# Optimization experiments

Hardware: AMD Instinct MI355X
Metric: run time of the kernel (lower is better)

## Reference

```python
"""Hybrid chunk-causal streaming encoder: one inference step for two request groups.

Each of the DEPTH layers (shared weights for both groups) computes, with post-LayerNorm and
DeepNorm residual scaling x <- LN(ALPHA * x + f(x)):
  1. macaron half-step SwiGLU FFN:      x <- LN1(ALPHA*x + 0.5*FFN1(x))
  2. parallel token mixers on the same normalised x, one combined input projection whose columns
     hold [MLA q-latent | MLA kv-latent | MLA rotary key | band q | band k | band v | gate_a | gate_b]:
       A: multi-head latent attention (low-rank KV latent + decoupled rotary key), block-causal chunk mask
       B: chunked attention over the own chunk + 8 previous chunks with a learned clipped relative bias
     merged as sigmoid(gate_a)*(A @ w_proj_a) + sigmoid(gate_b)*(B @ w_proj_b), then @ w_out;
     x <- LN2(ALPHA*x + mix)
  3. macaron half-step SwiGLU FFN:      x <- LN3(ALPHA*x + 0.5*FFN2(x))

Inputs:
  x_prompt        (BATCH, SEQ, D_MODEL)      first SEQ frames of new streams, positions 0..SEQ-1
  x_sample        (DEC_BATCH, DEC_SEQ, D_MODEL) next frames of running streams, positions PAST_LEN..
  cache_mla_ckv   (DEPTH, DEC_BATCH, PAST_LEN, KV_LORA)   normalised KV latent rows
  cache_mla_krope (DEPTH, DEC_BATCH, PAST_LEN, ROPE_DIM)  rotated decoupled key rows
  cache_band_k    (DEPTH, DEC_BATCH, min(BAND_WINDOW, PAST_LEN), H_B, D_B) newest band keys
  cache_band_v    (DEPTH, DEC_BATCH, min(BAND_WINDOW, PAST_LEN), H_B, D_B) newest band values
  then the stacked per-layer weights (leading dim DEPTH).

Output tuple:
  y_prompt             (BATCH, SEQ, D_MODEL)
  y_sample             (DEC_BATCH, DEC_SEQ, D_MODEL)
  new_mla_ckv_prompt   (DEPTH, BATCH, SEQ, KV_LORA)
  new_mla_krope_prompt (DEPTH, BATCH, SEQ, ROPE_DIM)
  new_band_k_prompt    (DEPTH, BATCH, min(BAND_WINDOW, SEQ), H_B, D_B)
  new_band_v_prompt    (DEPTH, BATCH, min(BAND_WINDOW, SEQ), H_B, D_B)
  new_mla_ckv_sample   (DEPTH, DEC_BATCH, DEC_SEQ, KV_LORA)
  new_mla_krope_sample (DEPTH, DEC_BATCH, DEC_SEQ, ROPE_DIM)
  new_band_k_sample    (DEPTH, DEC_BATCH, DEC_SEQ, H_B, D_B)
  new_band_v_sample    (DEPTH, DEC_BATCH, DEC_SEQ, H_B, D_B)
"""
import functools
import jax, jax.numpy as jnp
from jax import lax

D_MODEL = 1024
BATCH = 16
SEQ = 2048
DEPTH = 4
DEC_BATCH = 8
DEC_SEQ = 64
PAST_LEN = 4096

CHUNK = 64
H_A = 8
Q_LORA = 768
KV_LORA = 256
NOPE_DIM = 64
ROPE_DIM = 32
V_DIM = 64
ROPE_BASE = 10000.0
MLA_SCALE = (NOPE_DIM + ROPE_DIM) ** -0.5
MLA_Q_BLOCK = 128
H_B = 8
D_B = 64
LEFT_CHUNKS = 8
BAND_WINDOW = LEFT_CHUNKS * CHUNK
MAX_REL = 128
BAND_SCALE = D_B ** -0.5
D_FF = 2816
ALPHA = (2 * DEPTH) ** 0.25
BETA = (8 * DEPTH) ** -0.25
NORM_EPS = 1e-5
NEG_INF = -1e30
IN_COLS = Q_LORA + KV_LORA + ROPE_DIM + 3 * H_B * D_B + 2 * D_MODEL
IN_SPLITS = (Q_LORA,
             Q_LORA + KV_LORA,
             Q_LORA + KV_LORA + ROPE_DIM,
             Q_LORA + KV_LORA + ROPE_DIM + H_B * D_B,
             Q_LORA + KV_LORA + ROPE_DIM + 2 * H_B * D_B,
             Q_LORA + KV_LORA + ROPE_DIM + 3 * H_B * D_B,
             Q_LORA + KV_LORA + ROPE_DIM + 3 * H_B * D_B + D_MODEL)


def layer_norm(x, g, b):
    xf = x.astype(jnp.float32)
    mu = jnp.mean(xf, axis=-1, keepdims=True)
    var = jnp.mean(jnp.square(xf - mu), axis=-1, keepdims=True)
    return ((xf - mu) * lax.rsqrt(var + NORM_EPS) * g + b).astype(x.dtype)


def rms_norm(x, g):
    xf = x.astype(jnp.float32)
    return (xf * lax.rsqrt(jnp.mean(jnp.square(xf), -1, keepdims=True) + NORM_EPS) * g).astype(x.dtype)


def rope(x, pos):
    half = ROPE_DIM // 2
    inv = ROPE_BASE ** (-jnp.arange(half, dtype=jnp.float32) / half)
    ang = pos.astype(jnp.float32)[:, None] * inv[None, :]
    cos = jnp.cos(ang)[None, :, None, :]
    sin = jnp.sin(ang)[None, :, None, :]
    x1 = x[..., :half].astype(jnp.float32)
    x2 = x[..., half:].astype(jnp.float32)
    return jnp.concatenate([x1 * cos - x2 * sin, x2 * cos + x1 * sin], axis=-1).astype(x.dtype)


def swiglu(x, w1, w2):
    a, g = jnp.split(x @ w1, 2, axis=-1)
    return (jax.nn.silu(a) * g) @ w2


def rel_bias_lookup(table, rel):
    return table[:, jnp.clip(rel, -MAX_REL, MAX_REL) + MAX_REL].astype(jnp.float32)


def mla_prompt(q_abs, q_rope, ckv, kr):
    B, S = ckv.shape[:2]
    nb = S // MLA_Q_BLOCK
    key_chunk = jnp.arange(S, dtype=jnp.int32) // CHUNK

    def block(args):
        qa, qr, qpos = args
        s = (jnp.einsum('bqhc,bkc->bhqk', qa, ckv) + jnp.einsum('bqhr,bkr->bhqk', qr, kr)).astype(jnp.float32) * MLA_SCALE
        mask = key_chunk[None, :] <= (qpos // CHUNK)[:, None]
        s = jnp.where(mask[None, None], s, NEG_INF)
        p = jax.nn.softmax(s, axis=-1).astype(ckv.dtype)
        return jnp.einsum('bhqk,bkc->bqhc', p, ckv)

    to_blocks = lambda t: jnp.moveaxis(t.reshape(B, nb, MLA_Q_BLOCK, *t.shape[2:]), 1, 0)
    qpos = jnp.arange(S, dtype=jnp.int32).reshape(nb, MLA_Q_BLOCK)
    o = lax.map(block, (to_blocks(q_abs), to_blocks(q_rope), qpos))
    return jnp.moveaxis(o, 0, 1).reshape(B, S, H_A, KV_LORA)


def mla_sample(q_abs, q_rope, ckv, kr, cache_ckv, cache_kr):
    keys_c = jnp.concatenate([cache_ckv.astype(ckv.dtype), ckv], axis=1)
    keys_r = jnp.concatenate([cache_kr.astype(kr.dtype), kr], axis=1)
    s = (jnp.einsum('bqhc,bkc->bhqk', q_abs, keys_c) + jnp.einsum('bqhr,bkr->bhqk', q_rope, keys_r)).astype(jnp.float32) * MLA_SCALE
    p = jax.nn.softmax(s, axis=-1).astype(ckv.dtype)
    return jnp.einsum('bhqk,bkc->bqhc', p, keys_c)


def band_prompt(qb, kb, vb, rel_bias):
    B, S = qb.shape[:2]
    nc = S // CHUNK
    L = LEFT_CHUNKS

    def band(t):
        tp = jnp.pad(t, ((0, 0), (L * CHUNK, 0), (0, 0), (0, 0))).reshape(B, nc + L, CHUNK, H_B, D_B)
        return jnp.concatenate([tp[:, j:j + nc] for j in range(L + 1)], axis=2)

    k_band, v_band = band(kb), band(vb)
    qc = qb.reshape(B, nc, CHUNK, H_B, D_B)
    slot = jnp.arange((L + 1) * CHUNK, dtype=jnp.int32)
    rel = L * CHUNK + jnp.arange(CHUNK, dtype=jnp.int32)[:, None] - slot[None, :]
    bias = rel_bias_lookup(rel_bias, rel)
    valid = (jnp.arange(nc, dtype=jnp.int32)[:, None] - L + slot[None, :] // CHUNK) >= 0
    s = jnp.einsum('bcqhd,bckhd->bchqk', qc, k_band).astype(jnp.float32) * BAND_SCALE + bias[None, None]
    s = jnp.where(valid[None, :, None, None, :], s, NEG_INF)
    p = jax.nn.softmax(s, axis=-1).astype(qb.dtype)
    return jnp.einsum('bchqk,bckhd->bcqhd', p, v_band).reshape(B, S, H_B * D_B)


def band_sample(qb, kb, vb, rel_bias, cache_k, cache_v):
    B, T = qb.shape[:2]
    R = cache_k.shape[1]
    k = jnp.concatenate([cache_k.astype(kb.dtype), kb], axis=1)
    v = jnp.concatenate([cache_v.astype(vb.dtype), vb], axis=1)
    q_pos = R + jnp.arange(T, dtype=jnp.int32)
    k_pos = jnp.arange(R + T, dtype=jnp.int32)
    bias = rel_bias_lookup(rel_bias, q_pos[:, None] - k_pos[None, :])
    s = jnp.einsum('bqhd,bkhd->bhqk', qb, k).astype(jnp.float32) * BAND_SCALE + bias[None]
    p = jax.nn.softmax(s, axis=-1).astype(qb.dtype)
    return jnp.einsum('bhqk,bkhd->bqhd', p, v).reshape(B, T, H_B * D_B)


def trunk_layer(x, pos, mla_fn, band_fn, w):
    (ln1_g, ln1_b, f1_w1, f1_w2, w_in, q_g, w_uq, kv_g, w_uk, w_uv, rel_bias,
     w_pa, w_pb, w_out, ln2_g, ln2_b, f2_w1, f2_w2, ln3_g, ln3_b) = w
    B, S = x.shape[:2]
    x = layer_norm(ALPHA * x + 0.5 * swiglu(x, f1_w1, f1_w2), ln1_g, ln1_b)
    z = x @ w_in
    q_lat, ckv_raw, kr_raw, qb, kb, vb, g_a, g_b = jnp.split(z, IN_SPLITS, axis=-1)
    q = (rms_norm(q_lat, q_g) @ w_uq).reshape(B, S, H_A, NOPE_DIM + ROPE_DIM)
    q_rope = rope(q[..., NOPE_DIM:], pos)
    q_abs = jnp.einsum('bshn,chn->bshc', q[..., :NOPE_DIM], w_uk.reshape(KV_LORA, H_A, NOPE_DIM))
    ckv = rms_norm(ckv_raw, kv_g)
    kr = rope(kr_raw[:, :, None, :], pos)[:, :, 0, :]
    o_lat = mla_fn(q_abs, q_rope, ckv, kr)
    o_a = jnp.einsum('bshc,chv->bshv', o_lat, w_uv.reshape(KV_LORA, H_A, V_DIM)).reshape(B, S, H_A * V_DIM)
    qb = qb.reshape(B, S, H_B, D_B)
    kb = kb.reshape(B, S, H_B, D_B)
    vb = vb.reshape(B, S, H_B, D_B)
    o_b = band_fn(qb, kb, vb, rel_bias)
    mix = (jax.nn.sigmoid(g_a) * (o_a @ w_pa) + jax.nn.sigmoid(g_b) * (o_b @ w_pb)) @ w_out
    x = layer_norm(ALPHA * x + mix, ln2_g, ln2_b)
    x = layer_norm(ALPHA * x + 0.5 * swiglu(x, f2_w1, f2_w2), ln3_g, ln3_b)
    return x, ckv, kr, kb, vb


def setup_inputs(seed: int = 0) -> dict:
    key = jax.random.key(seed)
    ks = iter(jax.random.split(key, 32))

    def nrm(shape, scale):
        return scale * jax.random.normal(next(ks), shape, jnp.float32)

    def gain(shape):
        return 1.0 + nrm(shape, 0.02)

    L, D = DEPTH, D_MODEL
    band_rows = min(BAND_WINDOW, PAST_LEN)
    return {
        "x_prompt": nrm((BATCH, SEQ, D), 1.0),
        "x_sample": nrm((DEC_BATCH, DEC_SEQ, D), 1.0),
        "cache_mla_ckv": nrm((L, DEC_BATCH, PAST_LEN, KV_LORA), 1.0),
        "cache_mla_krope": nrm((L, DEC_BATCH, PAST_LEN, ROPE_DIM), 1.0),
        "cache_band_k": nrm((L, DEC_BATCH, band_rows, H_B, D_B), 1.0),
        "cache_band_v": nrm((L, DEC_BATCH, band_rows, H_B, D_B), 1.0),
        "ln1_g": gain((L, D)),
        "ln1_b": nrm((L, D), 0.02),
        "ffn1_w1": nrm((L, D, 2 * D_FF), D ** -0.5),
        "ffn1_w2": nrm((L, D_FF, D), BETA * D_FF ** -0.5),
        "w_in": nrm((L, D, IN_COLS), D ** -0.5),
        "mla_q_norm_g": gain((L, Q_LORA)),
        "mla_w_uq": nrm((L, Q_LORA, H_A * (NOPE_DIM + ROPE_DIM)), Q_LORA ** -0.5),
        "mla_kv_norm_g": gain((L, KV_LORA)),
        "mla_w_uk": nrm((L, KV_LORA, H_A * NOPE_DIM), KV_LORA ** -0.5),
        "mla_w_uv": nrm((L, KV_LORA, H_A * V_DIM), KV_LORA ** -0.5),
        "band_rel_bias": nrm((L, H_B, 2 * MAX_REL + 1), 0.5),
        "w_proj_a": nrm((L, H_A * V_DIM, D), (H_A * V_DIM) ** -0.5),
        "w_proj_b": nrm((L, H_B * D_B, D), (H_B * D_B) ** -0.5),
        "w_out": nrm((L, D, D), BETA * D ** -0.5),
        "ln2_g": gain((L, D)),
        "ln2_b": nrm((L, D), 0.02),
        "ffn2_w1": nrm((L, D, 2 * D_FF), D ** -0.5),
        "ffn2_w2": nrm((L, D_FF, D), BETA * D_FF ** -0.5),
        "ln3_g": gain((L, D)),
        "ln3_b": nrm((L, D), 0.02),
    }


def reference(x_prompt, x_sample, cache_mla_ckv, cache_mla_krope, cache_band_k, cache_band_v,
              ln1_g, ln1_b, ffn1_w1, ffn1_w2, w_in, mla_q_norm_g, mla_w_uq, mla_kv_norm_g,
              mla_w_uk, mla_w_uv, band_rel_bias, w_proj_a, w_proj_b, w_out,
              ln2_g, ln2_b, ffn2_w1, ffn2_w2, ln3_g, ln3_b):
    S = x_prompt.shape[1]
    T = x_sample.shape[1]
    past = cache_mla_ckv.shape[2]
    pos_p = jnp.arange(S, dtype=jnp.int32)
    pos_s = past + jnp.arange(T, dtype=jnp.int32)
    band_rows_p = min(BAND_WINDOW, S)
    xp, xs = x_prompt, x_sample
    ckv_p, kr_p, kb_p, vb_p = [], [], [], []
    ckv_s, kr_s, kb_s, vb_s = [], [], [], []
    for l in range(DEPTH):
        w = (ln1_g[l], ln1_b[l], ffn1_w1[l], ffn1_w2[l], w_in[l], mla_q_norm_g[l], mla_w_uq[l],
             mla_kv_norm_g[l], mla_w_uk[l], mla_w_uv[l], band_rel_bias[l], w_proj_a[l], w_proj_b[l],
             w_out[l], ln2_g[l], ln2_b[l], ffn2_w1[l], ffn2_w2[l], ln3_g[l], ln3_b[l])
        xp, c, r, k, v = trunk_layer(xp, pos_p, mla_prompt, band_prompt, w)
        ckv_p.append(c)
        kr_p.append(r)
        kb_p.append(k[:, S - band_rows_p:])
        vb_p.append(v[:, S - band_rows_p:])
        xs, c, r, k, v = trunk_layer(
            xs, pos_s,
            functools.partial(mla_sample, cache_ckv=cache_mla_ckv[l], cache_kr=cache_mla_krope[l]),
            functools.partial(band_sample, cache_k=cache_band_k[l], cache_v=cache_band_v[l]),
            w)
        ckv_s.append(c)
        kr_s.append(r)
        kb_s.append(k)
        vb_s.append(v)
    return (xp, xs,
            jnp.stack(ckv_p), jnp.stack(kr_p), jnp.stack(kb_p), jnp.stack(vb_p),
            jnp.stack(ckv_s), jnp.stack(kr_s), jnp.stack(kb_s), jnp.stack(vb_s))
```

## Files before the change

kernel.hip:

```cpp
#include <hip/hip_runtime.h>
#include <hip/hip_cooperative_groups.h>
#include <cstdio>
#include <cstdint>
namespace cg = cooperative_groups;
namespace pg8 {
#define PG8_LAS __attribute__((address_space(3)))
typedef unsigned short bf16_t;
typedef short bf16x8 __attribute__((ext_vector_type(8)));
typedef float f32x4 __attribute__((ext_vector_type(4)));
typedef unsigned u32x4 __attribute__((ext_vector_type(4)));
constexpr int BM = 256, BK = 64, HALF = 128, HTB = HALF * BK * 2  , STAGE_BYTES = 8 * HTB, NXCD = 8, WGM = 8;

__host__ __device__ __forceinline__ int lds_byte(int r, int c) { const int st = (r >> 4) * 2 + (c >> 5), rr = r & 15, cc = c & 31, ob = rr * 64 + cc * 2; return st * 1024 + (ob ^ (((ob >> 9) & 1) << 5)); }
__host__ __device__ __forceinline__ void stage_rc(int b, int& R, int& C) { const int st = b / 1024, sb = b % 1024, swz = sb ^ (((sb >> 9) & 1) << 5); R = (st >> 1) * 16 + swz / 64; C = (st & 1) * 32 + (swz % 64) / 2; }
__host__ __device__ __forceinline__ int perm32(int rho) { const int n = rho >> 4, i = rho & 15; return 8 * (i >> 2) + 4 * n + (i & 3); }

struct Unit { int pm, pn; };
struct Gemm { const bf16_t* A; const bf16_t* Bt; int M, N, K; };

struct StaticOrder {
    int nM, nN, nwg, G, c;
    __host__ __device__ void init(int M, int N, int G_, int c_) { nM = M / BM; nN = N / BM; nwg = nM * nN; G = G_; c = c_; }
    __host__ __device__ bool next(int i, Unit& u) const {
        const long L = (long)i * G + c; if (L >= nwg) return false;
        int wgid = (int)L; { const int q = nwg / NXCD, r = nwg % NXCD, xcd = wgid % NXCD, off = wgid / NXCD; wgid = (xcd < r ? xcd * (q + 1) : r * (q + 1) + (xcd - r) * q) + off; }
        const int nig = WGM * nN, gid = wgid / nig, fm = gid * WGM, gsz = (nM - fm) < WGM ? (nM - fm) : WGM;
        u.pm = fm + ((wgid % nig) % gsz); u.pn = (wgid % nig) / gsz; return true;
    }
    __device__ __forceinline__ void a_ready(const Unit&) const {}
    __device__ __forceinline__ void done(const Unit&) const {}
};

__device__ __forceinline__ unsigned cvt_pk_bf16(float lo, float hi) { unsigned r; asm volatile("v_cvt_pk_bf16_f32 %0, %1, %2" : "=v"(r) : "v"(lo), "v"(hi)); return r; }
typedef float f32x2 __attribute__((ext_vector_type(2)));
template <class Epi, class Sched, bool ALIGN_EPI = false, bool SP2 = false>
__device__ __forceinline__ void gemm_phase(PG8_LAS unsigned char* lds, const Gemm g, const Sched& S, const Epi& E) {
    int tid_ = threadIdx.x; asm volatile("" : "+v"(tid_)); const int tid = tid_, wid = __builtin_amdgcn_readfirstlane(tid >> 6), lane = tid & 63, wr = wid >> 2, wc = wid & 3, fr = lane & 15, fq = lane >> 4;
    int K_ = g.K; asm volatile("" : "+s"(K_)); const int K = K_, nt = K / BK;
    unsigned voffA[2], voffB[2];
#pragma unroll
    for (int i = 0; i < 2; ++i) { int R, C; stage_rc(tid * 16 + i * 8192, R, C); const int Rb = Epi::PERM ? ((R & ~31) + perm32(R & 31)) : R;
        voffA[i] = (unsigned)(R * K + C) * 2u; voffB[i] = (unsigned)(Rb * K + C) * 2u; }
    const size_t kstep = (size_t)(BK * 2);
    const size_t hstep = (size_t)HALF * K * 2;
    const size_t tstep = 2 * hstep;
    const unsigned ldsw = (unsigned)wid * 1024u;
    const int aoff = lds_byte(wr * 64 + fr, fq * 8), boff = lds_byte(wc * 32 + fr, fq * 8);
#define PG8_SA(b, h) (((b) * 2 + (h)) * HTB)
#define PG8_SB(b, h) ((4 + (b) * 2 + (h)) * HTB)
#define PG8_STAGE(bufoff, gbase, voff) do { _Pragma("unroll") for (int _i = 0; _i < 2; ++_i) \
        __builtin_amdgcn_global_load_lds((const unsigned*)((const char*)(gbase) + (voff)[_i]), (PG8_LAS unsigned*)(lds + (bufoff) + ldsw + _i * 8192), 16, 0, 0); } while (0)
#define PG8_LDA(dst, b, h) do { _Pragma("unroll") for (int m = 0; m < 4; ++m) _Pragma("unroll") for (int k = 0; k < 2; ++k) dst[m][k] = *(const PG8_LAS bf16x8*)(lds + PG8_SA(b, h) + aoff + m * 2048 + k * 1024); } while (0)
#define PG8_LDB(dst, b, h) do { _Pragma("unroll") for (int n = 0; n < 2; ++n) _Pragma("unroll") for (int k = 0; k < 2; ++k) dst[n][k] = *(const PG8_LAS bf16x8*)(lds + PG8_SB(b, h) + boff + n * 2048 + k * 1024); } while (0)
#define PG8_MMA(ai, bj, At, Bt) do { __builtin_amdgcn_s_setprio(1); _Pragma("unroll") for (int m = 0; m < 4; ++m) _Pragma("unroll") for (int n = 0; n < 2; ++n) _Pragma("unroll") for (int k = 0; k < 2; ++k) \
        acc[ai][bj][m][n] = __builtin_amdgcn_mfma_f32_16x16x32_bf16(Bt[n][k], At[m][k], acc[ai][bj][m][n], 0, 0, 0); __builtin_amdgcn_s_setprio(0); } while (0)
#define PG8_WAIT_V(n) asm volatile("s_waitcnt vmcnt(" #n ")" ::: "memory")
#define PG8_WAIT_L(n) asm volatile("s_waitcnt lgkmcnt(" #n ")" ::: "memory")
#define PG8_BAR __builtin_amdgcn_s_barrier()
#define PG8_SCHED __builtin_amdgcn_sched_barrier(0)
    Unit cur, nxt; int ui = 0;
    if (!S.next(0, cur)) return;
    f32x4 acc[2][2][4][2];
#pragma unroll
    for (int a = 0; a < 2; ++a)
#pragma unroll
        for (int b = 0; b < 2; ++b)
#pragma unroll
            for (int m = 0; m < 4; ++m)
#pragma unroll
                for (int n = 0; n < 2; ++n) acc[a][b][m][n] = (f32x4){0.f, 0.f, 0.f, 0.f};
    bf16x8 At[4][2], B0[2][2], B1[2][2];
    const char* cA = (const char*)g.A + (size_t)cur.pm * tstep; const char* cB = (const char*)g.Bt + (size_t)cur.pn * tstep;
    S.a_ready(cur);
    if constexpr (SP2) {
        PG8_STAGE(PG8_SB(0, 0), cB, voffB); PG8_STAGE(PG8_SB(0, 1), cB + hstep, voffB); PG8_STAGE(PG8_SA(0, 0), cA, voffA); PG8_STAGE(PG8_SA(0, 1), cA + hstep, voffA);
        if (wr == 1) PG8_BAR;
        PG8_WAIT_V(2); PG8_BAR;
        PG8_STAGE(PG8_SB(1, 0), cB + kstep, voffB); PG8_STAGE(PG8_SA(1, 0), cA + kstep, voffA); PG8_STAGE(PG8_SB(1, 1), cB + hstep + kstep, voffB);
        PG8_WAIT_V(6); PG8_BAR;
    } else {
        PG8_STAGE(PG8_SB(0, 0), cB, voffB); PG8_STAGE(PG8_SA(0, 0), cA, voffA); PG8_STAGE(PG8_SB(0, 1), cB + hstep, voffB); PG8_STAGE(PG8_SA(0, 1), cA + hstep, voffA);
        if (wr == 1) PG8_BAR;
        PG8_WAIT_V(4); PG8_BAR;
        PG8_STAGE(PG8_SB(1, 0), cB + kstep, voffB); PG8_STAGE(PG8_SA(1, 0), cA + kstep, voffA); PG8_STAGE(PG8_SB(1, 1), cB + hstep + kstep, voffB);
        PG8_WAIT_V(6); PG8_BAR;
    }
    for (;;) {
        const bool has_next = S.next(ui + 1, nxt);
        const char* nA = has_next ? (const char*)g.A + (size_t)nxt.pm * tstep : cA; const char* nB = has_next ? (const char*)g.Bt + (size_t)nxt.pn * tstep : cB;
        for (int t = 0; t < nt; t += 2) {
            const bool last = (t == nt - 2);
            const char* a1 = cA + (size_t)(t + 1) * kstep;
            const char* a2 = last ? nA : cA + (size_t)(t + 2) * kstep; const char* b2 = last ? nB : cB + (size_t)(t + 2) * kstep;
            const char* a3 = a2 + kstep; const char* b3 = b2 + kstep;
            if (last && has_next) S.a_ready(nxt);
            if constexpr (SP2) {
            PG8_LDB(B0, 0, 0); PG8_LDB(B1, 0, 1); PG8_SCHED; PG8_LDA(At, 0, 0); PG8_STAGE(PG8_SA(1, 1), a1 + hstep, voffA);
            PG8_WAIT_V(8); PG8_WAIT_L(0); PG8_BAR; PG8_MMA(0, 0, At, B0); PG8_MMA(0, 1, At, B1); PG8_BAR; PG8_SCHED;
            PG8_LDA(At, 0, 1); PG8_STAGE(PG8_SB(0, 0), b2, voffB); PG8_STAGE(PG8_SB(0, 1), b2 + hstep, voffB); PG8_STAGE(PG8_SA(0, 0), a2, voffA);
            PG8_WAIT_V(8); PG8_WAIT_L(0); PG8_BAR; PG8_MMA(1, 0, At, B0); PG8_MMA(1, 1, At, B1); PG8_BAR; PG8_SCHED;
            PG8_LDB(B0, 1, 0); PG8_LDB(B1, 1, 1); PG8_SCHED; PG8_LDA(At, 1, 0); PG8_STAGE(PG8_SA(0, 1), a2 + hstep, voffA);
            PG8_WAIT_V(8); PG8_WAIT_L(0); PG8_BAR; PG8_MMA(0, 0, At, B0); PG8_MMA(0, 1, At, B1); PG8_BAR; PG8_SCHED;
            PG8_LDA(At, 1, 1); PG8_STAGE(PG8_SB(1, 0), b3, voffB); PG8_STAGE(PG8_SB(1, 1), b3 + hstep, voffB); PG8_STAGE(PG8_SA(1, 0), a3, voffA);
            PG8_WAIT_V(8); PG8_WAIT_L(0); PG8_BAR; PG8_MMA(1, 0, At, B0); PG8_MMA(1, 1, At, B1); PG8_BAR; PG8_SCHED;
            } else {
            PG8_LDB(B0, 0, 0); PG8_SCHED; PG8_LDA(At, 0, 0); PG8_STAGE(PG8_SA(1, 1), a1 + hstep, voffA);
            PG8_WAIT_L(8); PG8_BAR; PG8_WAIT_L(0); PG8_MMA(0, 0, At, B0); PG8_BAR; PG8_SCHED;
            PG8_LDB(B1, 0, 1); PG8_STAGE(PG8_SB(0, 0), b2, voffB);
            PG8_BAR; PG8_WAIT_L(0); PG8_MMA(0, 1, At, B1); PG8_BAR;
            PG8_LDA(At, 0, 1); PG8_STAGE(PG8_SA(0, 0), a2, voffA);
            PG8_BAR; PG8_WAIT_L(0); PG8_MMA(1, 0, At, B0); PG8_BAR; PG8_SCHED;
            PG8_STAGE(PG8_SB(0, 1), b2 + hstep, voffB);
            PG8_WAIT_V(6); PG8_BAR; PG8_MMA(1, 1, At, B1); PG8_BAR;
            PG8_LDB(B0, 1, 0); PG8_SCHED; PG8_LDA(At, 1, 0); PG8_STAGE(PG8_SA(0, 1), a2 + hstep, voffA);
            PG8_WAIT_L(8); PG8_BAR; PG8_WAIT_L(0); PG8_MMA(0, 0, At, B0); PG8_BAR; PG8_SCHED;
            PG8_LDB(B1, 1, 1); PG8_STAGE(PG8_SB(1, 0), b3, voffB);
            PG8_BAR; PG8_WAIT_L(0); PG8_MMA(0, 1, At, B1); PG8_BAR;
            PG8_LDA(At, 1, 1); PG8_STAGE(PG8_SA(1, 0), a3, voffA);
            PG8_BAR; PG8_WAIT_L(0); PG8_MMA(1, 0, At, B0); PG8_BAR; PG8_SCHED;
            PG8_STAGE(PG8_SB(1, 1), b3 + hstep, voffB);
            PG8_WAIT_V(6); PG8_BAR; PG8_MMA(1, 1, At, B1); PG8_BAR;
            }
        }
        if constexpr (ALIGN_EPI) { if (wr == 0) PG8_BAR; }
        if constexpr (!Epi::AFTER_DRAIN) { E(acc, cur, wr, wc, fr, fq); S.done(cur); }
        if (!has_next) break;
#pragma unroll
        for (int a = 0; a < 2; ++a)
#pragma unroll
            for (int b = 0; b < 2; ++b)
#pragma unroll
                for (int m = 0; m < 4; ++m)
#pragma unroll
                    for (int n = 0; n < 2; ++n) acc[a][b][m][n] = (f32x4){0.f, 0.f, 0.f, 0.f};
        cur = nxt; cA = nA; cB = nB; ++ui;
        if constexpr (ALIGN_EPI) { if (wr == 1) PG8_BAR; }
    }
    PG8_WAIT_V(0);
    if constexpr (!ALIGN_EPI) { if (wr == 0) PG8_BAR; }
    PG8_BAR;
    if constexpr (Epi::AFTER_DRAIN) { E.fused(acc, cur, wr, wc, fr, fq, lds, wid, lane); S.done(cur); }
#undef PG8_SA
#undef PG8_SB
#undef PG8_STAGE
#undef PG8_LDA
#undef PG8_LDB
#undef PG8_MMA
#undef PG8_WAIT_V
#undef PG8_WAIT_L
#undef PG8_BAR
#undef PG8_SCHED
}
}

#define LAS __attribute__((address_space(3)))
typedef unsigned short bf16_t;
typedef short bf16x8 __attribute__((ext_vector_type(8)));
typedef short s16x4 __attribute__((ext_vector_type(4)));
typedef float f32x4 __attribute__((ext_vector_type(4)));
typedef float f32x16 __attribute__((ext_vector_type(16)));
typedef unsigned u32x4 __attribute__((ext_vector_type(4)));
typedef unsigned u32x2 __attribute__((ext_vector_type(2)));

constexpr int DEPTH = 4, MP = 32768, MS = 512, M = MP + MS, MC = 32768, MALL = M + MC;
constexpr int D = 1024, DFF = 2816, NIN = 4864, INC = 4640, MB = M + 4096;
constexpr float ALPHA = 1.681792830507429f, LOG2E = 1.4426950408889634f, EPS = 1e-5f;
constexpr float QS_MLA = 0.14724444602590306f, QS_BAND = 0.18033688011112042f;
__device__ const double INVREV[16] = {0.15915494309189535, 0.08949940160889101, 0.050329212104487035, 0.0283021958306234, 0.015915494309189534, 0.008949940160889102,
    0.005032921210448704, 0.00283021958306234, 0.0015915494309189536, 0.0008949940160889102, 0.0005032921210448703, 0.00028302195830623395, 0.00015915494309189535,
    8.949940160889102e-05, 5.0329212104487035e-05, 2.8302195830623396e-05};

constexpr size_t O_Y = 0, O_CKV_P = (size_t)M * D, O_KR_P = O_CKV_P + (size_t)DEPTH * MP * 256, O_BK_P = O_KR_P + (size_t)DEPTH * MP * 32,
    O_BV_P = O_BK_P + (size_t)DEPTH * 16 * 512 * 512, O_CKV_S = O_BV_P + (size_t)DEPTH * 16 * 512 * 512, O_KR_S = O_CKV_S + (size_t)DEPTH * MS * 256,
    O_BK_S = O_KR_S + (size_t)DEPTH * MS * 32, O_BV_S = O_BK_S + (size_t)DEPTH * MS * 512, O_END = O_BV_S + (size_t)DEPTH * MS * 512;

constexpr size_t al256(size_t x) { return (x + 255) & ~(size_t)255; }
constexpr size_t WS_CTL = 0, WS_SSQQ = 1u << 20, WS_SSQC = 3u << 20, WS_W = 4u << 20;
constexpr size_t SZ_W1 = (size_t)5632 * 1024 * 2, SZ_W2 = (size_t)1024 * 2816 * 2, SZ_WIN = (size_t)NIN * 1024 * 2, SZ_WUQ = (size_t)768 * 768 * 2, SZ_WUKV = (size_t)1024 * 256 * 2,
    SZ_WP = (size_t)1024 * 512 * 2, SZ_WO = (size_t)1024 * 1024 * 2;
constexpr size_t WS_W1A = WS_W, WS_W2A = WS_W1A + SZ_W1, WS_W1B = WS_W2A + SZ_W2, WS_W2B = WS_W1B + SZ_W1, WS_WIN = WS_W2B + SZ_W2, WS_WUQ = WS_WIN + SZ_WIN,
    WS_WUKV = WS_WUQ + SZ_WUQ, WS_WPA = WS_WUKV + SZ_WUKV, WS_WPB = WS_WPA + SZ_WP, WS_WOUT = WS_WPB + SZ_WP, WS_WEND = WS_WOUT + SZ_WO;
constexpr size_t WS_XB = al256(WS_WEND), WS_ZQ = WS_XB + (size_t)M * D * 2  , WS_CKVB = WS_ZQ + (size_t)M * 768 * 2, WS_KR = WS_CKVB + (size_t)MALL * 256 * 2,
    WS_QB = WS_KR + (size_t)MALL * 32 * 2, WS_KB = WS_QB + (size_t)M * 512 * 2, WS_VB = WS_KB + (size_t)MB * 512 * 2, WS_KNV = WS_VB + (size_t)MB * 512 * 2,
    WS_OB = WS_KNV + (size_t)MALL * 1024 * 2, WS_H = WS_OB + (size_t)M * 512 * 2, WS_GA = WS_H, WS_GB = WS_GA + (size_t)M * D * 2, WS_Q = WS_GB + (size_t)M * D * 2,
    WS_END = WS_H + (size_t)M * DFF * 2;
static_assert(WS_Q + (size_t)M * 768 * 2 == WS_END, "H overlays GA|GB|Q exactly");

__device__ __forceinline__ unsigned cvtpk(float lo, float hi) { typedef float f2 __attribute__((ext_vector_type(2))); typedef __bf16 b2 __attribute__((ext_vector_type(2)));
    f2 v = {lo, hi}; b2 b = __builtin_convertvector(v, b2); return __builtin_bit_cast(unsigned, b); }
__device__ __forceinline__ u32x4 pack8(f32x4 a, f32x4 b) { u32x4 w; w.x = cvtpk(a[0], a[1]); w.y = cvtpk(a[2], a[3]); w.z = cvtpk(b[0], b[1]); w.w = cvtpk(b[2], b[3]); return w; }
__device__ __forceinline__ float bf2f(unsigned short h) { return __uint_as_float((unsigned)h << 16); }
__device__ __forceinline__ float sigmoidf_(float x) { return __builtin_amdgcn_rcpf(1.f + __expf(-x)); }
__device__ __forceinline__ int row_pos(int m) { return m < MP ? (m & 2047) : 4096 + ((m - MP) & 63); }
__device__ __forceinline__ void rope_cs(int pos, int i, float& c, float& s) { double rev = (double)pos * INVREV[i]; rev -= floor(rev); const float r = (float)rev; s = __builtin_amdgcn_sinf(r); c = __builtin_amdgcn_cosf(r); }

using pg8::Unit;
#define EPI_ARGS const f32x4 (&acc)[2][2][4][2], const Unit& u, int wr, int wc, int fr, int fq
#define FOR_AI_M _Pragma("unroll") for (int ai = 0; ai < 2; ++ai) _Pragma("unroll") for (int m = 0; m < 4; ++m)

struct EpiSwiglu { static constexpr bool PERM = true, AFTER_DRAIN = false; bf16_t* H;
    __device__ __forceinline__ void operator()(EPI_ARGS) const {
        const int row0 = u.pm * 256 + wr * 64 + fr, col0 = u.pn * 128 + wc * 32 + 8 * fq;
        FOR_AI_M { const int row = row0 + ai * 128 + m * 16; f32x4 h0, h1;
#pragma unroll
            for (int i = 0; i < 4; ++i) { const float a = acc[ai][0][m][0][i], b = acc[ai][0][m][1][i]; h0[i] = a * sigmoidf_(a) * acc[ai][1][m][0][i]; h1[i] = b * sigmoidf_(b) * acc[ai][1][m][1][i]; }
            *(u32x4*)(H + (size_t)row * DFF + col0) = pack8(h0, h1); }
    } };
struct EpiResid { static constexpr bool PERM = true, AFTER_DRAIN = false; float* X; float s;
    __device__ __forceinline__ void operator()(EPI_ARGS) const {
        const int row0 = u.pm * 256 + wr * 64 + fr, col0 = u.pn * 256 + wc * 32 + 8 * fq;
        FOR_AI_M { float* xp = X + (size_t)(row0 + ai * 128 + m * 16) * D + col0;
#pragma unroll
            for (int bj = 0; bj < 2; ++bj)
#pragma unroll
                for (int n = 0; n < 2; ++n) { f32x4* p = (f32x4*)(xp + bj * 128 + 4 * n); *p = *p * ALPHA + acc[ai][bj][m][n] * s; } }
    } };
struct EpiPlain { static constexpr bool PERM = true, AFTER_DRAIN = false; bf16_t* O; int ldc;
    __device__ __forceinline__ void operator()(EPI_ARGS) const {
        const int row0 = u.pm * 256 + wr * 64 + fr, col0 = u.pn * 256 + wc * 32 + 8 * fq;
        FOR_AI_M { bf16_t* op = O + (size_t)(row0 + ai * 128 + m * 16) * ldc + col0;
#pragma unroll
            for (int bj = 0; bj < 2; ++bj) *(u32x4*)(op + bj * 128) = pack8(acc[ai][bj][m][0], acc[ai][bj][m][1]); }
    } };
template <int MODE> struct EpiGate { static constexpr bool PERM = true, AFTER_DRAIN = false; bf16_t* T; const bf16_t* G;
    __device__ __forceinline__ void operator()(EPI_ARGS) const {
        const int row0 = u.pm * 256 + wr * 64 + fr, col0 = u.pn * 256 + wc * 32 + 8 * fq;
        FOR_AI_M { const size_t off = (size_t)(row0 + ai * 128 + m * 16) * D + col0;
#pragma unroll
            for (int bj = 0; bj < 2; ++bj) { const bf16x8 t = *(const bf16x8*)(T + off + bj * 128); f32x4 r0, r1;
                if (MODE == 0) {
#pragma unroll
                    for (int i = 0; i < 4; ++i) { r0[i] = bf2f((unsigned short)t[i]) * acc[ai][bj][m][0][i]; r1[i] = bf2f((unsigned short)t[4 + i]) * acc[ai][bj][m][1][i]; }
                } else { const bf16x8 g = *(const bf16x8*)(G + off + bj * 128);
#pragma unroll
                    for (int i = 0; i < 4; ++i) { r0[i] = bf2f((unsigned short)t[i]) + bf2f((unsigned short)g[i]) * acc[ai][bj][m][0][i]; r1[i] = bf2f((unsigned short)t[4 + i]) + bf2f((unsigned short)g[4 + i]) * acc[ai][bj][m][1][i]; }
                }
                *(u32x4*)(T + off + bj * 128) = pack8(r0, r1); } }
    } };
struct EpiWin { static constexpr bool PERM = true, AFTER_DRAIN = false;
    bf16_t *ZQ, *KR, *QB, *KB, *VB, *GA, *GB; float *ssq_q, *ssq_c, *out; int layer;
    __device__ __forceinline__ void operator()(EPI_ARGS) const {
        const int pn = u.pn, row0 = u.pm * 256 + wr * 64 + fr, cw = wc * 32 + 8 * fq;
        const bool samp = u.pm >= 128;
        if (pn < 3) {
            FOR_AI_M { const int row = row0 + ai * 128 + m * 16; float ss = 0.f;
#pragma unroll
                for (int bj = 0; bj < 2; ++bj) { const f32x4 a = acc[ai][bj][m][0], b = acc[ai][bj][m][1]; ss += (a[0] * a[0] + a[1] * a[1]) + (a[2] * a[2] + a[3] * a[3]) + (b[0] * b[0] + b[1] * b[1]) + (b[2] * b[2] + b[3] * b[3]);
                    *(u32x4*)(ZQ + (size_t)row * 768 + pn * 256 + bj * 128 + cw) = pack8(a, b); }
                ss += __shfl_xor(ss, 16); ss += __shfl_xor(ss, 32);
                if (fq == 0) ssq_q[(size_t)row * 12 + pn * 4 + wc] = ss; }
        } else if (pn == 3) {
            FOR_AI_M { const int row = row0 + ai * 128 + m * 16; float ss = 0.f;
                float* op = samp ? out + O_CKV_S + ((size_t)layer * MS + (row - MP)) * 256 : out + O_CKV_P + ((size_t)layer * MP + row) * 256;
#pragma unroll
                for (int bj = 0; bj < 2; ++bj) { const f32x4 a = acc[ai][bj][m][0], b = acc[ai][bj][m][1]; ss += (a[0] * a[0] + a[1] * a[1]) + (a[2] * a[2] + a[3] * a[3]) + (b[0] * b[0] + b[1] * b[1]) + (b[2] * b[2] + b[3] * b[3]);
                    *(f32x4*)(op + bj * 128 + cw) = a; *(f32x4*)(op + bj * 128 + cw + 4) = b; }
                ss += __shfl_xor(ss, 16); ss += __shfl_xor(ss, 32);
                if (fq == 0) ssq_c[(size_t)row * 4 + wc] = ss; }
        } else if (pn == 4) {
            if (wc == 0) {
                FOR_AI_M { const int row = row0 + ai * 128 + m * 16, pos = row_pos(row);
                    float* op = samp ? out + O_KR_S + ((size_t)layer * MS + (row - MP)) * 32 : out + O_KR_P + ((size_t)layer * MP + row) * 32;
                    const f32x4 a = acc[ai][0][m][0], b = acc[ai][0][m][1]; const float v[8] = {a[0], a[1], a[2], a[3], b[0], b[1], b[2], b[3]}; float r[8];
#pragma unroll
                    for (int j = 0; j < 4; ++j) { const int i = 4 * fq + j; float c, s; rope_cs(pos, i, c, s); const float x1 = v[2 * j], x2 = v[2 * j + 1];
                        r[2 * j] = x1 * c - x2 * s; r[2 * j + 1] = x2 * c + x1 * s; op[i] = r[2 * j]; op[16 + i] = r[2 * j + 1]; }
                    *(u32x4*)(KR + (size_t)row * 32 + 8 * fq) = pack8((f32x4){r[0], r[1], r[2], r[3]}, (f32x4){r[4], r[5], r[6], r[7]}); }
            }
        } else if (pn < 7) {
            FOR_AI_M { const int row = row0 + ai * 128 + m * 16;
#pragma unroll
                for (int bj = 0; bj < 2; ++bj) *(u32x4*)(QB + (size_t)row * 512 + (pn - 5) * 256 + bj * 128 + cw) = pack8(acc[ai][bj][m][0] * QS_BAND, acc[ai][bj][m][1] * QS_BAND); }
        } else if (pn < 11) {
            const bool isv = pn >= 9; bf16_t* B = isv ? VB : KB; const int c0 = ((pn - 7) & 1) * 256 + cw;
            const bool wout = samp || ((u.pm & 7) >= 6);
            FOR_AI_M { const int row = row0 + ai * 128 + m * 16;
                float* op = samp ? out + (isv ? O_BV_S : O_BK_S) + ((size_t)layer * MS + (row - MP)) * 512
                                 : out + (isv ? O_BV_P : O_BK_P) + (((size_t)layer * 16 + (row >> 11)) * 512 + ((row & 2047) - 1536)) * 512;
#pragma unroll
                for (int bj = 0; bj < 2; ++bj) { const f32x4 a = acc[ai][bj][m][0], b = acc[ai][bj][m][1];
                    *(u32x4*)(B + (size_t)row * 512 + c0 + bj * 128) = pack8(a, b);
                    if (wout) { *(f32x4*)(op + c0 + bj * 128) = a; *(f32x4*)(op + c0 + bj * 128 + 4) = b; } } }
        } else {
            bf16_t* G = pn < 15 ? GA : GB; const int c0 = ((pn - 11) & 3) * 256 + cw;
            FOR_AI_M { const int row = row0 + ai * 128 + m * 16;
#pragma unroll
                for (int bj = 0; bj < 2; ++bj) { f32x4 a = acc[ai][bj][m][0], b = acc[ai][bj][m][1];
#pragma unroll
                    for (int i = 0; i < 4; ++i) { a[i] = sigmoidf_(a[i]); b[i] = sigmoidf_(b[i]); }
                    *(u32x4*)(G + (size_t)row * D + c0 + bj * 128) = pack8(a, b); } }
        }
    } };
struct EpiQ { static constexpr bool PERM = true, AFTER_DRAIN = false; bf16_t* Q; const float* ssq_q;
    __device__ __forceinline__ void operator()(EPI_ARGS) const {
        const int row0 = u.pm * 256 + wr * 64 + fr, col0 = u.pn * 256 + wc * 32 + 8 * fq;
        FOR_AI_M { const int row = row0 + ai * 128 + m * 16; const f32x4* sp = (const f32x4*)(ssq_q + (size_t)row * 12);
            const f32x4 s0 = sp[0], s1 = sp[1], s2 = sp[2];
            const float ss = ((s0[0] + s0[1]) + (s0[2] + s0[3])) + ((s1[0] + s1[1]) + (s1[2] + s1[3])) + ((s2[0] + s2[1]) + (s2[2] + s2[3]));
            const float sc = QS_MLA * __builtin_amdgcn_rsqf(ss * (1.0f / 768.0f) + EPS);
#pragma unroll
            for (int bj = 0; bj < 2; ++bj) { f32x4 a = acc[ai][bj][m][0] * sc, b = acc[ai][bj][m][1] * sc;
                const int cb = 8 * u.pn + 4 * bj + wc;
                if (cb % 3 == 2) { const int pos = row_pos(row); const float v[8] = {a[0], a[1], a[2], a[3], b[0], b[1], b[2], b[3]}; float r[8];
#pragma unroll
                    for (int j = 0; j < 4; ++j) { float c, s; rope_cs(pos, 4 * fq + j, c, s); r[2 * j] = v[2 * j] * c - v[2 * j + 1] * s; r[2 * j + 1] = v[2 * j + 1] * c + v[2 * j] * s; }
                    a = (f32x4){r[0], r[1], r[2], r[3]}; b = (f32x4){r[4], r[5], r[6], r[7]}; }
                *(u32x4*)(Q + (size_t)row * 768 + col0 + bj * 128) = pack8(a, b); } }
    } };

#define LDS_WAIT() asm volatile("s_waitcnt lgkmcnt(0)" ::: "memory")
__device__ __forceinline__ void t_item(const float* src, int ldn, int K, int k0, int cbase, bool ilv, const float* kscale, bf16_t* dst, int n0, LAS float* scr, int lane) {
    const int c = lane & 7;
    if (cbase < 0) {
#pragma unroll
        for (int j = 0; j < 4; ++j) { const int n = (lane >> 3) + 8 * j; *(u32x4*)(dst + (size_t)(n0 + n) * K + k0 + 8 * c) = (u32x4){0u, 0u, 0u, 0u}; }
        return;
    }
#pragma unroll 8
    for (int i = 0; i < 32; ++i) { const int kk = 2 * i + (lane >> 5); float v = src[(size_t)(k0 + kk) * ldn + cbase + (lane & 31)]; if (kscale) v *= kscale[k0 + kk]; scr[kk * 33 + (lane & 31)] = v; }
    LDS_WAIT(); asm volatile("" ::: "memory");
#pragma unroll
    for (int j = 0; j < 4; ++j) { const int n = (lane >> 3) + 8 * j; const int sc = ilv ? ((n >> 1) + 16 * (n & 1)) : n; const LAS float* s = scr + (8 * c) * 33 + sc;
        u32x4 o; o.x = cvtpk(s[0 * 33], s[1 * 33]); o.y = cvtpk(s[2 * 33], s[3 * 33]); o.z = cvtpk(s[4 * 33], s[5 * 33]); o.w = cvtpk(s[6 * 33], s[7 * 33]);
        *(u32x4*)(dst + (size_t)(n0 + n) * K + k0 + 8 * c) = o; }
    LDS_WAIT(); asm volatile("" ::: "memory");
}
struct Params { const float* in[26]; float* out; unsigned char* ws; };

__device__ __forceinline__ void convert_phase(const Params& P, int l, LAS unsigned char* lds, int G) {
    int tid_ = threadIdx.x; asm volatile("" : "+v"(tid_)); const int tid = tid_, lane = tid & 63, wave = tid >> 6;
    LAS float* scr = (LAS float*)(lds + wave * 8448);
    const int gw = blockIdx.x * 8 + wave, NGW = G * 8;
    unsigned char* ws = P.ws;
    constexpr int I_W1 = 16 * 176, I_W2 = 44 * 32, I_WIN = 16 * 152, I_WUQ = 12 * 24, I_WUK = 4 * 16, I_WP = 8 * 32, I_WO = 16 * 32;
    constexpr int NITEMS = 2 * (I_W1 + I_W2) + I_WIN + I_WUQ + 2 * I_WUK + 2 * I_WP + I_WO;
    for (int it = gw; it < NITEMS; it += NGW) {
        int r = it;
#pragma unroll
        for (int f = 0; f < 2; ++f) {
            if (r >= 0 && r < I_W1) { const int kb = r / 176, nb = r % 176, n0 = nb * 32, t = n0 >> 8, j = n0 & 255; const int cb = j < 128 ? 128 * t + j : DFF + 128 * t + (j - 128);
                t_item(P.in[f ? 22 : 8] + (size_t)l * 1024 * 5632, 5632, 1024, kb * 64, cb, false, nullptr, (bf16_t*)(ws + (f ? WS_W1B : WS_W1A)), n0, scr, lane); r = -1; }
            if (r >= 0) r -= I_W1;
            if (r >= 0 && r < I_W2) { const int kb = r / 32, nb = r % 32;
                t_item(P.in[f ? 23 : 9] + (size_t)l * 2816 * 1024, 1024, 2816, kb * 64, nb * 32, false, nullptr, (bf16_t*)(ws + (f ? WS_W2B : WS_W2A)), nb * 32, scr, lane); r = -1; }
            if (r >= 0) r -= I_W2;
        }
        if (r < 0) continue;
        if (r < I_WIN) { const int kb = r / 152, nb = r % 152, n0 = nb * 32; int cb; bool il = false;
            if (n0 < 1024) cb = n0; else if (n0 == 1024) { cb = 1024; il = true; } else if (n0 < 1280) cb = -1; else cb = n0 - 1280 + 1056;
            t_item(P.in[10] + (size_t)l * 1024 * INC, INC, 1024, kb * 64, cb, il, nullptr, (bf16_t*)(ws + WS_WIN), n0, scr, lane); continue; } r -= I_WIN;
        if (r < I_WUQ) { const int kb = r / 24, nb = r % 24;
            t_item(P.in[12] + (size_t)l * 768 * 768, 768, 768, kb * 64, nb * 32, (nb % 3) == 2, P.in[11] + l * 768, (bf16_t*)(ws + WS_WUQ), nb * 32, scr, lane); continue; } r -= I_WUQ;
        if (r < I_WUK) { const int kb = r / 16, nb = r % 16; t_item(P.in[14] + (size_t)l * 256 * 512, 512, 256, kb * 64, nb * 32, false, nullptr, (bf16_t*)(ws + WS_WUKV), nb * 32, scr, lane); continue; } r -= I_WUK;
        if (r < I_WUK) { const int kb = r / 16, nb = r % 16; t_item(P.in[15] + (size_t)l * 256 * 512, 512, 256, kb * 64, nb * 32, false, nullptr, (bf16_t*)(ws + WS_WUKV), 512 + nb * 32, scr, lane); continue; } r -= I_WUK;
        if (r < I_WP) { const int kb = r / 32, nb = r % 32; t_item(P.in[17] + (size_t)l * 512 * 1024, 1024, 512, kb * 64, nb * 32, false, nullptr, (bf16_t*)(ws + WS_WPA), nb * 32, scr, lane); continue; } r -= I_WP;
        if (r < I_WP) { const int kb = r / 32, nb = r % 32; t_item(P.in[18] + (size_t)l * 512 * 1024, 1024, 512, kb * 64, nb * 32, false, nullptr, (bf16_t*)(ws + WS_WPB), nb * 32, scr, lane); continue; } r -= I_WP;
        { const int kb = r / 32, nb = r % 32; t_item(P.in[19] + (size_t)l * 1024 * 1024, 1024, 1024, kb * 64, nb * 32, false, nullptr, (bf16_t*)(ws + WS_WOUT), nb * 32, scr, lane); }
    }
    const size_t gt = (size_t)blockIdx.x * 512 + tid, NT = (size_t)G * 512;
    { const f32x4* s = (const f32x4*)(P.in[2] + (size_t)l * MC * 256); u32x2* d = (u32x2*)((bf16_t*)(ws + WS_CKVB) + (size_t)M * 256);
      for (size_t i = gt; i < (size_t)MC * 64; i += NT) { const f32x4 v = s[i]; d[i] = (u32x2){cvtpk(v[0], v[1]), cvtpk(v[2], v[3])}; } }
    { const f32x4* s = (const f32x4*)(P.in[4] + (size_t)l * 4096 * 512); u32x2* d = (u32x2*)((bf16_t*)(ws + WS_KB) + (size_t)M * 512);
      for (size_t i = gt; i < (size_t)4096 * 128; i += NT) { const f32x4 v = s[i]; d[i] = (u32x2){cvtpk(v[0], v[1]), cvtpk(v[2], v[3])}; } }
    { const f32x4* s = (const f32x4*)(P.in[5] + (size_t)l * 4096 * 512); u32x2* d = (u32x2*)((bf16_t*)(ws + WS_VB) + (size_t)M * 512);
      for (size_t i = gt; i < (size_t)4096 * 128; i += NT) { const f32x4 v = s[i]; d[i] = (u32x2){cvtpk(v[0], v[1]), cvtpk(v[2], v[3])}; } }
    { const float* s = P.in[3] + (size_t)l * MC * 32; bf16_t* d = (bf16_t*)(ws + WS_KR) + (size_t)M * 32;
      for (size_t i = gt; i < (size_t)MC * 4; i += NT) { const size_t row = i >> 2; const int c = (int)(i & 3); const f32x4 a = *(const f32x4*)(s + row * 32 + 4 * c), b = *(const f32x4*)(s + row * 32 + 16 + 4 * c);
          *(u32x4*)(d + row * 32 + 8 * c) = (u32x4){cvtpk(a[0], b[0]), cvtpk(a[1], b[1]), cvtpk(a[2], b[2]), cvtpk(a[3], b[3])}; } }
    if (l == 0) {
        f32x4* X = (f32x4*)P.out; u32x2* XB = (u32x2*)(ws + WS_XB); const f32x4* xp = (const f32x4*)P.in[0]; const f32x4* xs = (const f32x4*)P.in[1];
        for (size_t i = gt; i < (size_t)M * 256; i += NT) { const f32x4 v = i < (size_t)MP * 256 ? xp[i] : xs[i - (size_t)MP * 256]; X[i] = v; XB[i] = (u32x2){cvtpk(v[0], v[1]), cvtpk(v[2], v[3])}; }
    }
}

__device__ __forceinline__ float wave_sum(float v) {
#pragma unroll
    for (int o = 1; o < 64; o <<= 1) v += __shfl_xor(v, o);
    return v;
}
__device__ __forceinline__ void ln_phase(float* X, bf16_t* XB, const float* g, const float* b, int G) {
    int tid_ = threadIdx.x; asm volatile("" : "+v"(tid_)); const int lane = tid_ & 63, gw = blockIdx.x * 8 + (tid_ >> 6), NGW = G * 8;
    f32x4 gv[4], bv[4];
#pragma unroll
    for (int j = 0; j < 4; ++j) { gv[j] = ((const f32x4*)g)[lane + 64 * j]; bv[j] = ((const f32x4*)b)[lane + 64 * j]; }
    for (int m = gw; m < M; m += NGW) {
        f32x4* xr = (f32x4*)(X + (size_t)m * D) + lane; f32x4 v[4]; float s = 0.f;
#pragma unroll
        for (int j = 0; j < 4; ++j) { v[j] = xr[64 * j]; s += (v[j][0] + v[j][1]) + (v[j][2] + v[j][3]); }
        const float mean = wave_sum(s) * (1.f / D); float s2 = 0.f;
#pragma unroll
        for (int j = 0; j < 4; ++j) { v[j] = v[j] - mean; s2 += (v[j][0] * v[j][0] + v[j][1] * v[j][1]) + (v[j][2] * v[j][2] + v[j][3] * v[j][3]); }
        const float rstd = 1.f / sqrtf(wave_sum(s2) * (1.f / D) + EPS);
        u32x2* o8 = (u32x2*)(XB + (size_t)m * D) + lane;
#pragma unroll
        for (int j = 0; j < 4; ++j) { const f32x4 y = v[j] * rstd * gv[j] + bv[j]; xr[64 * j] = y; o8[64 * j] = (u32x2){cvtpk(y[0], y[1]), cvtpk(y[2], y[3])}; }
    }
}
__device__ __forceinline__ void ckv_phase(float* out, int l, const float* ssq_c, const float* g, bf16_t* CKVB, int G) {
    int tid_ = threadIdx.x; asm volatile("" : "+v"(tid_)); const int lane = tid_ & 63, gw = blockIdx.x * 8 + (tid_ >> 6), NGW = G * 8;
    const f32x4 gv = ((const f32x4*)g)[lane];
    for (int m = gw; m < M; m += NGW) {
        float* op = m >= MP ? out + O_CKV_S + ((size_t)l * MS + (m - MP)) * 256 : out + O_CKV_P + ((size_t)l * MP + m) * 256;
        const f32x4 sp = *(const f32x4*)(ssq_c + (size_t)m * 4); const float rstd = __builtin_amdgcn_rsqf(((sp[0] + sp[1]) + (sp[2] + sp[3])) * (1.f / 256.f) + EPS);
        f32x4 v = ((f32x4*)op)[lane]; v = v * rstd * gv; ((f32x4*)op)[lane] = v;
        ((u32x2*)(CKVB + (size_t)m * 256))[lane] = (u32x2){cvtpk(v[0], v[1]), cvtpk(v[2], v[3])};
    }
}

namespace att {
constexpr int KSTR = 208, L_K = 0, L_V = 2 * 64 * KSTR, L_TAB = L_V + 2 * 8192, L_Q = L_TAB + 1040, L_END = L_Q + 16;
struct Desc { int type, h, qrow0, nqc, c0, t_lo, t_hi, tc, cbase, nbase; };
__device__ __forceinline__ int crow(int r, int hi) { return (r & 3) + 8 * (r >> 2) + 4 * hi; }
__device__ __forceinline__ float xmax(float m) { auto rr = __builtin_amdgcn_permlane32_swap(__float_as_uint(m), __float_as_uint(m), false, false); return fmaxf(__uint_as_float(rr[0]), __uint_as_float(rr[1])); }
__device__ __forceinline__ float xsum(float m) { auto rr = __builtin_amdgcn_permlane32_swap(__float_as_uint(m), __float_as_uint(m), false, false); return __uint_as_float(rr[0]) + __uint_as_float(rr[1]); }
typedef short v4i16_t __attribute__((ext_vector_type(4)));
__device__ __forceinline__ s16x4 vtr(const LAS unsigned char* p) { return __builtin_bit_cast(s16x4, __builtin_amdgcn_ds_read_tr16_b64_v4i16((LAS v4i16_t*)p)); }

template <int TYPE>
__device__ __forceinline__ void unit(const Desc u, const bf16_t* Qp, int qld, const bf16_t* Kp, int kld, const bf16_t* Vp, int vld, const bf16_t* KRp, const float* tab_g, bf16_t* Op, LAS unsigned char* lds) {
    constexpr int NS = TYPE == 0 ? 6 : 4;
    int tid_ = threadIdx.x; asm volatile("" : "+v"(tid_)); const int tid = tid_, lane = tid & 63, w = __builtin_amdgcn_readfirstlane(tid >> 6), r32 = lane & 31, hi = lane >> 5;
    const bool wact = (w >> 1) < u.nqc; const int cw = u.c0 + (w >> 1);
    const int skey = tid >> 3, sch = tid & 7, rkey = (tid >> 2) & 63, rch = tid & 3;
    LAS float* tab = (LAS float*)(lds + L_TAB);
    if (TYPE == 1) { for (int i = tid; i < 257; i += 512) tab[i] = tab_g[i] * LOG2E; }
    const int qrow = u.qrow0 + 32 * w + r32;
    bf16x8 qf[NS];
    if (wact) {
#pragma unroll
        for (int s = 0; s < NS; ++s) qf[s] = *(const bf16x8*)(Qp + (size_t)qrow * qld + 16 * s + 8 * hi);
    }
    u32x4 kreg, vreg, rreg = (u32x4){0u, 0u, 0u, 0u};
#define ATT_LOADG(t) do { const int row_ = ((t) < u.tc) ? u.cbase + 64 * (t) : u.nbase + 64 * ((t) - u.tc); \
        kreg = *(const u32x4*)(Kp + (size_t)(row_ + skey) * kld + sch * 8); vreg = *(const u32x4*)(Vp + (size_t)(row_ + skey) * vld + sch * 8); \
        if (TYPE == 0 && tid < 256) rreg = *(const u32x4*)(KRp + (size_t)(row_ + rkey) * 32 + rch * 8); } while (0)
#define ATT_STOREL(b) do { *(LAS u32x4*)(lds + L_K + (b) * 64 * KSTR + skey * KSTR + sch * 16) = kreg; \
        *(LAS u32x4*)(lds + L_V + (b) * 8192 + ((skey >> 3) * 2 + (sch >> 2)) * 512 + (skey & 7) * 64 + (sch & 3) * 16) = vreg; \
        if (TYPE == 0 && tid < 256) *(LAS u32x4*)(lds + L_K + (b) * 64 * KSTR + rkey * KSTR + 128 + rch * 16) = rreg; } while (0)
    float m_run = -1e30f, l_run = 0.f; f32x16 o0 = {}, o1 = {};
    const int vlane = (4 * hi + ((lane >> 2) & 3)) * 64 + ((lane >> 4) & 1) * 32 + (lane & 3) * 8;
    ATT_LOADG(u.t_lo); ATT_STOREL(0); __syncthreads();
    for (int t = u.t_lo; t <= u.t_hi; ++t) {
        const int buf = (t - u.t_lo) & 1;
        if (t < u.t_hi) ATT_LOADG(t + 1);
        if (wact && t <= cw && (TYPE == 0 || t >= cw - 8)) {
            const LAS unsigned char* Kb = lds + L_K + buf * 64 * KSTR + r32 * KSTR + hi * 16;
            f32x16 p0 = {}, p1 = {};
#pragma unroll
            for (int s = 0; s < NS; ++s) { const bf16x8 k0 = *(const LAS bf16x8*)(Kb + s * 32), k1 = *(const LAS bf16x8*)(Kb + 32 * KSTR + s * 32);
                p0 = __builtin_amdgcn_mfma_f32_32x32x16_bf16(k0, qf[s], p0, 0, 0, 0); p1 = __builtin_amdgcn_mfma_f32_32x32x16_bf16(k1, qf[s], p1, 0, 0, 0); }
            if (TYPE == 1) { const int dc = cw - t;
                if (dc >= 3) { const float c = tab[256];
#pragma unroll
                    for (int r = 0; r < 16; ++r) { p0[r] += c; p1[r] += c; } }
                else { const int base = dc * 64 + (w & 1) * 32 + r32 + 128;
#pragma unroll
                    for (int r = 0; r < 16; ++r) { const int i0 = base - crow(r, hi), i1 = i0 - 32; p0[r] += tab[min(max(i0, 0), 256)]; p1[r] += tab[min(max(i1, 0), 256)]; } } }
            float mx = fmaxf(p0[0], p1[0]);
#pragma unroll
            for (int r = 1; r < 16; ++r) mx = fmaxf(mx, fmaxf(p0[r], p1[r]));
            mx = xmax(mx);
            const float mn = fmaxf(m_run, mx), alpha = __builtin_amdgcn_exp2f(m_run - mn); m_run = mn;
            float sum = 0.f;
#pragma unroll
            for (int r = 0; r < 16; ++r) { p0[r] = __builtin_amdgcn_exp2f(p0[r] - mn); p1[r] = __builtin_amdgcn_exp2f(p1[r] - mn); sum += p0[r] + p1[r]; }
            l_run = l_run * alpha + sum;
#pragma unroll
            for (int r = 0; r < 16; ++r) { o0[r] *= alpha; o1[r] *= alpha; }
            bf16x8 pf[2][2];
#pragma unroll
            for (int a = 0; a < 2; ++a) {
                pf[0][a] = __builtin_bit_cast(bf16x8, (u32x4){cvtpk(p0[8 * a], p0[8 * a + 1]), cvtpk(p0[8 * a + 2], p0[8 * a + 3]), cvtpk(p0[8 * a + 4], p0[8 * a + 5]), cvtpk(p0[8 * a + 6], p0[8 * a + 7])});
                pf[1][a] = __builtin_bit_cast(bf16x8, (u32x4){cvtpk(p1[8 * a], p1[8 * a + 1]), cvtpk(p1[8 * a + 2], p1[8 * a + 3]), cvtpk(p1[8 * a + 4], p1[8 * a + 5]), cvtpk(p1[8 * a + 6], p1[8 * a + 7])}); }
            const LAS unsigned char* Vb = lds + L_V + buf * 8192 + vlane;
#pragma unroll
            for (int kh = 0; kh < 2; ++kh)
#pragma unroll
                for (int a = 0; a < 2; ++a) {
                    { const s16x4 lo = vtr(Vb + (8 * kh + 4 * a) * 512), h4 = vtr(Vb + (8 * kh + 4 * a) * 512 + 1024);
                      const bf16x8 vf = (bf16x8){lo[0], lo[1], lo[2], lo[3], h4[0], h4[1], h4[2], h4[3]}; o0 = __builtin_amdgcn_mfma_f32_32x32x16_bf16(vf, pf[kh][a], o0, 0, 0, 0); }
                    { const s16x4 lo = vtr(Vb + (8 * kh + 4 * a + 1) * 512), h4 = vtr(Vb + (8 * kh + 4 * a + 1) * 512 + 1024);
                      const bf16x8 vf = (bf16x8){lo[0], lo[1], lo[2], lo[3], h4[0], h4[1], h4[2], h4[3]}; o1 = __builtin_amdgcn_mfma_f32_32x32x16_bf16(vf, pf[kh][a], o1, 0, 0, 0); }
                }
        }
        if (t < u.t_hi) ATT_STOREL(buf ^ 1);
        __syncthreads();
    }
    if (wact) {
        const float inv = 1.0f / xsum(l_run);
        bf16_t* op = Op + (size_t)qrow * 512;
#pragma unroll
        for (int g = 0; g < 4; ++g) {
            *(u32x2*)(op + 8 * g + 4 * hi) = (u32x2){cvtpk(o0[4 * g] * inv, o0[4 * g + 1] * inv), cvtpk(o0[4 * g + 2] * inv, o0[4 * g + 3] * inv)};
            *(u32x2*)(op + 32 + 8 * g + 4 * hi) = (u32x2){cvtpk(o1[4 * g] * inv, o1[4 * g + 1] * inv), cvtpk(o1[4 * g + 2] * inv, o1[4 * g + 3] * inv)}; }
    }
#undef ATT_LOADG
#undef ATT_STOREL
}

constexpr int NU_SM = 64, NU_A = 640, NU_B = 768, NU_C = 128, NU_D = 64, NU_E = 512, NUNITS = NU_SM + NU_A + NU_B + NU_C + NU_D + NU_E;
__device__ __forceinline__ Desc decode(int idx) {
    Desc d; int type, b, h, qb = 0; bool samp = false;
    if (idx < NU_SM) { type = 0; samp = true; b = idx >> 3; h = idx & 7; }
    else { idx -= NU_SM;
        if (idx < NU_A) { type = 0; qb = 7 - idx / 128; b = (idx % 128) >> 3; h = idx & 7; }
        else { idx -= NU_A;
            if (idx < NU_B) { type = 1; qb = 7 - idx / 128; b = (idx % 128) >> 3; h = idx & 7; }
            else { idx -= NU_B;
                if (idx < NU_C) { type = 0; qb = 2; b = idx >> 3; h = idx & 7; }
                else { idx -= NU_C;
                    if (idx < NU_D) { type = 1; samp = true; b = idx >> 3; h = idx & 7; }
                    else { idx -= NU_D; const int s = idx / 128; type = (s & 1) ? 0 : 1; qb = s < 2 ? 1 : 0; b = (idx % 128) >> 3; h = idx & 7; } } } } }
    d.type = type; d.h = h;
    if (samp) { d.qrow0 = MP + 64 * b; d.nqc = 1; d.t_lo = 0; d.nbase = MP + 64 * b;
        if (type == 0) { d.c0 = 64; d.t_hi = 64; d.tc = 64; d.cbase = M + 4096 * b; } else { d.c0 = 8; d.t_hi = 8; d.tc = 8; d.cbase = M + 512 * b; } }
    else { d.qrow0 = b * 2048 + 256 * qb; d.nqc = 4; d.c0 = 4 * qb; d.t_hi = 4 * qb + 3; d.tc = 0; d.cbase = 0; d.nbase = b * 2048; d.t_lo = type == 0 ? 0 : max(0, 4 * qb - 8); }
    return d;
}
__device__ __forceinline__ void phase(unsigned char* ws, const float* relb  , unsigned* ctr, LAS unsigned char* lds) {
    int tid_ = threadIdx.x; asm volatile("" : "+v"(tid_)); const int tid = tid_; LAS int* sq = (LAS int*)(lds + L_Q);
    const bf16_t* Q = (const bf16_t*)(ws + WS_Q); const bf16_t* KNV = (const bf16_t*)(ws + WS_KNV); const bf16_t* KR = (const bf16_t*)(ws + WS_KR);
    const bf16_t* QB = (const bf16_t*)(ws + WS_QB); const bf16_t* KB = (const bf16_t*)(ws + WS_KB); const bf16_t* VB = (const bf16_t*)(ws + WS_VB);
    bf16_t* OA = (bf16_t*)(ws + WS_ZQ); bf16_t* OB = (bf16_t*)(ws + WS_OB);
    for (;;) {
        if (tid == 0) *sq = (int)atomicAdd(ctr, 1u);
        __syncthreads(); const int idx = __builtin_amdgcn_readfirstlane(*sq); __syncthreads();
        if (idx >= NUNITS) break;
        const Desc d = decode(idx);
        if (d.type == 0) unit<0>(d, Q + d.h * 96, 768, KNV + d.h * 64, 1024, KNV + 512 + d.h * 64, 1024, KR, nullptr, OA + d.h * 64, lds);
        else unit<1>(d, QB + d.h * 64, 512, KB + d.h * 64, 512, VB + d.h * 64, 512, nullptr, relb + d.h * 257, OB + d.h * 64, lds);
    }
}
}
#ifndef PHMASK
#define PHMASK 0xFFFFFF
#endif

constexpr int LDS_BYTES = 147456;
#define PH_GEMM(EPI, ALIGN, Aptr, Bptr, Mrows, N, K, ...) do { pg8::Gemm g_{(const bf16_t*)(Aptr), (const bf16_t*)(Bptr), (Mrows), (N), (K)}; pg8::StaticOrder S_; S_.init((Mrows), (N), G, (int)blockIdx.x); \
        EPI E_{__VA_ARGS__}; pg8::gemm_phase<EPI, pg8::StaticOrder, ALIGN, true>(lds, g_, S_, E_); } while (0)

__global__ void __launch_bounds__(512, 2) fwd_megakernel(Params P) {
    extern __shared__ __attribute__((aligned(16))) unsigned char lds_raw[];
    LAS unsigned char* lds = (LAS unsigned char*)lds_raw;
    cg::grid_group grid = cg::this_grid();
    const int G = gridDim.x;
    unsigned char* ws = P.ws; float* X = P.out;
    bf16_t* XB = (bf16_t*)(ws + WS_XB); bf16_t* H = (bf16_t*)(ws + WS_H);
    float* ssq_q = (float*)(ws + WS_SSQQ); float* ssq_c = (float*)(ws + WS_SSQC);
    unsigned* ctl = (unsigned*)(ws + WS_CTL);
    for (int l = 0; l < DEPTH; ++l) {
#if (PHMASK >> 0) & 1
        convert_phase(P, l, lds, G);
#endif
        grid.sync();
#if (PHMASK >> 1) & 1
        PH_GEMM(EpiSwiglu, true, XB, ws + WS_W1A, M, 5632, 1024, H);
#endif
        grid.sync();
#if (PHMASK >> 2) & 1
        PH_GEMM(EpiResid, true, H, ws + WS_W2A, M, 1024, DFF, X, 0.5f);
#endif
        grid.sync();
#if (PHMASK >> 3) & 1
        ln_phase(X, XB, P.in[6] + l * D, P.in[7] + l * D, G);
#endif
        grid.sync();
#if (PHMASK >> 4) & 1
        PH_GEMM(EpiWin, true, XB, ws + WS_WIN, M, NIN, 1024, (bf16_t*)(ws + WS_ZQ), (bf16_t*)(ws + WS_KR), (bf16_t*)(ws + WS_QB), (bf16_t*)(ws + WS_KB), (bf16_t*)(ws + WS_VB),
                (bf16_t*)(ws + WS_GA), (bf16_t*)(ws + WS_GB), ssq_q, ssq_c, P.out, l);
#endif
        grid.sync();
#if (PHMASK >> 5) & 1
        ckv_phase(P.out, l, ssq_c, P.in[13] + l * 256, (bf16_t*)(ws + WS_CKVB), G);
#endif
        grid.sync();
#if (PHMASK >> 6) & 1
        PH_GEMM(EpiQ, true, ws + WS_ZQ, ws + WS_WUQ, M, 768, 768, (bf16_t*)(ws + WS_Q), ssq_q);
#endif
#if (PHMASK >> 7) & 1
        PH_GEMM(EpiPlain, true, ws + WS_CKVB, ws + WS_WUKV, MALL, 1024, 256, (bf16_t*)(ws + WS_KNV), 1024);
#endif
        grid.sync();
#if (PHMASK >> 8) & 1
        att::phase(ws, P.in[16] + (size_t)l * 8 * 257, ctl + 64 * l, lds);
#endif
        grid.sync();
#if (PHMASK >> 9) & 1
        PH_GEMM(EpiGate<0>, true, ws + WS_ZQ  , ws + WS_WPA, M, 1024, 512, (bf16_t*)(ws + WS_GA), nullptr);
#endif
#if (PHMASK >> 10) & 1
        PH_GEMM(EpiGate<1>, true, ws + WS_OB, ws + WS_WPB, M, 1024, 512, (bf16_t*)(ws + WS_GA), (const bf16_t*)(ws + WS_GB));
#endif
        grid.sync();
#if (PHMASK >> 11) & 1
        PH_GEMM(EpiResid, true, ws + WS_GA, ws + WS_WOUT, M, 1024, 1024, X, 1.0f);
#endif
        grid.sync();
#if (PHMASK >> 12) & 1
        ln_phase(X, XB, P.in[20] + l * D, P.in[21] + l * D, G);
#endif
        grid.sync();
#if (PHMASK >> 13) & 1
        PH_GEMM(EpiSwiglu, true, XB, ws + WS_W1B, M, 5632, 1024, H);
#endif
        grid.sync();
#if (PHMASK >> 14) & 1
        PH_GEMM(EpiResid, true, H, ws + WS_W2B, M, 1024, DFF, X, 0.5f);
#endif
        grid.sync();
#if (PHMASK >> 15) & 1
        ln_phase(X, XB, P.in[24] + l * D, P.in[25] + l * D, G);
#endif
        grid.sync();
    }
}

extern "C" void kernel_launch(void* const* d_in, const int* in_sizes, int n_in, void* d_out, int out_size, void* d_ws, size_t ws_size, hipStream_t stream) {
    static int grid = 0;
    if (grid == 0) {
        if (n_in != 26 || (size_t)out_size != O_END || ws_size < WS_END) { fprintf(stderr, "kernel_launch: unexpected sizes: n_in %d out %d (want %zu) ws %zu (need %zu)\n", n_in, out_size, (size_t)O_END, ws_size, (size_t)WS_END); grid = -1; return; }
        int dev = 0, cus = 0, per_cu = 0;
        hipGetDevice(&dev); hipDeviceGetAttribute(&cus, hipDeviceAttributeMultiprocessorCount, dev);
        if (hipFuncSetAttribute((const void*)fwd_megakernel, hipFuncAttributeMaxDynamicSharedMemorySize, LDS_BYTES) != hipSuccess) { fprintf(stderr, "kernel_launch: hipFuncSetAttribute failed\n"); grid = -1; return; }
        if (hipOccupancyMaxActiveBlocksPerMultiprocessor(&per_cu, (const void*)fwd_megakernel, 512, LDS_BYTES) != hipSuccess || per_cu < 1) { fprintf(stderr, "kernel_launch: occupancy query says %d\n", per_cu); per_cu = 1; }
        (void)hipGetLastError();
        grid = cus * per_cu;
    }
    if (grid < 0) return;
    hipMemsetAsync((char*)d_ws + WS_CTL, 0, 4096, stream);
    Params p{};
    for (int i = 0; i < 26; ++i) p.in[i] = (const float*)d_in[i];
    p.out = (float*)d_out; p.ws = (unsigned char*)d_ws;
    void* args[] = {&p};
    hipError_t e = hipLaunchCooperativeKernel((const void*)fwd_megakernel, dim3(grid), dim3(512), args, LDS_BYTES, stream);
    if (e != hipSuccess) fprintf(stderr, "cooperative launch failed: %s (grid %d)\n", hipGetErrorString(e), grid);
}
```

Measured before the change: 11.01 ms.

## Replace grid.sync with XCD-hierarchical barrier, double-buffer weights, fuse phases to drop syncs

Swaps cooperative grid.sync for a two-level barrier that groups workgroups by XCD and spins on agent-scope atomics. Weight conversion is double-buffered by layer parity so the next layer's conversion can run in the same phase as the previous layer's final LayerNorm. The bf16 CKV copy is written directly in the input-projection epilogue, and the RMS-norm gain and rstd are folded into a pre-scaled up-projection weight plus an epilogue, which removes a grid sync. The cache KNV GEMM is also overlapped with the first FFN GEMM. These changes cut barrier count and cost, at the price of more workspace, a custom barrier with timeout fallbacks, and added probe hooks.

```diff
diff --git a/kernel.hip b/kernel.hip
--- a/kernel.hip
+++ b/kernel.hip
@@ -179,8 +179,9 @@
 constexpr size_t SZ_W1 = (size_t)5632 * 1024 * 2, SZ_W2 = (size_t)1024 * 2816 * 2, SZ_WIN = (size_t)NIN * 1024 * 2, SZ_WUQ = (size_t)768 * 768 * 2, SZ_WUKV = (size_t)1024 * 256 * 2,
     SZ_WP = (size_t)1024 * 512 * 2, SZ_WO = (size_t)1024 * 1024 * 2;
 constexpr size_t WS_W1A = WS_W, WS_W2A = WS_W1A + SZ_W1, WS_W1B = WS_W2A + SZ_W2, WS_W2B = WS_W1B + SZ_W1, WS_WIN = WS_W2B + SZ_W2, WS_WUQ = WS_WIN + SZ_WIN,
-    WS_WUKV = WS_WUQ + SZ_WUQ, WS_WPA = WS_WUKV + SZ_WUKV, WS_WPB = WS_WPA + SZ_WP, WS_WOUT = WS_WPB + SZ_WP, WS_WEND = WS_WOUT + SZ_WO;
-constexpr size_t WS_XB = al256(WS_WEND), WS_ZQ = WS_XB + (size_t)M * D * 2  , WS_CKVB = WS_ZQ + (size_t)M * 768 * 2, WS_KR = WS_CKVB + (size_t)MALL * 256 * 2,
+    WS_WUKV = WS_WUQ + SZ_WUQ, WS_WUKVG = WS_WUKV + SZ_WUKV, WS_WPA = WS_WUKVG + SZ_WUKV, WS_WPB = WS_WPA + SZ_WP, WS_WOUT = WS_WPB + SZ_WP, WS_WEND = WS_WOUT + SZ_WO;
+constexpr size_t WSZ = al256(WS_WEND - WS_W);
+constexpr size_t WS_XB = WS_W + 2 * WSZ, WS_ZQ = WS_XB + (size_t)M * D * 2  , WS_CKVB = WS_ZQ + (size_t)M * 768 * 2, WS_KR = WS_CKVB + (size_t)MALL * 256 * 2,
     WS_QB = WS_KR + (size_t)MALL * 32 * 2, WS_KB = WS_QB + (size_t)M * 512 * 2, WS_VB = WS_KB + (size_t)MB * 512 * 2, WS_KNV = WS_VB + (size_t)MB * 512 * 2,
     WS_OB = WS_KNV + (size_t)MALL * 1024 * 2, WS_H = WS_OB + (size_t)M * 512 * 2, WS_GA = WS_H, WS_GB = WS_GA + (size_t)M * D * 2, WS_Q = WS_GB + (size_t)M * D * 2,
     WS_END = WS_H + (size_t)M * DFF * 2;
@@ -215,6 +216,14 @@
 #pragma unroll
                 for (int n = 0; n < 2; ++n) { f32x4* p = (f32x4*)(xp + bj * 128 + 4 * n); *p = *p * ALPHA + acc[ai][bj][m][n] * s; } }
     } };
+struct EpiPlainRstd { static constexpr bool PERM = true, AFTER_DRAIN = false; bf16_t* O; const float* ssq_c;
+    __device__ __forceinline__ void operator()(EPI_ARGS) const {
+        const int row0 = u.pm * 256 + wr * 64 + fr, col0 = u.pn * 256 + wc * 32 + 8 * fq;
+        FOR_AI_M { const int row = row0 + ai * 128 + m * 16; const f32x4 sp = *(const f32x4*)(ssq_c + (size_t)row * 4);
+            const float rs = __builtin_amdgcn_rsqf(((sp[0] + sp[1]) + (sp[2] + sp[3])) * (1.f / 256.f) + EPS); bf16_t* op = O + (size_t)row * 1024 + col0;
+#pragma unroll
+            for (int bj = 0; bj < 2; ++bj) *(u32x4*)(op + bj * 128) = pack8(acc[ai][bj][m][0] * rs, acc[ai][bj][m][1] * rs); }
+    } };
 struct EpiPlain { static constexpr bool PERM = true, AFTER_DRAIN = false; bf16_t* O; int ldc;
     __device__ __forceinline__ void operator()(EPI_ARGS) const {
         const int row0 = u.pm * 256 + wr * 64 + fr, col0 = u.pn * 256 + wc * 32 + 8 * fq;
@@ -238,7 +247,7 @@
                 *(u32x4*)(T + off + bj * 128) = pack8(r0, r1); } }
     } };
 struct EpiWin { static constexpr bool PERM = true, AFTER_DRAIN = false;
-    bf16_t *ZQ, *KR, *QB, *KB, *VB, *GA, *GB; float *ssq_q, *ssq_c, *out; int layer;
+    bf16_t *ZQ, *KR, *QB, *KB, *VB, *GA, *GB, *CKVB; float *ssq_q, *ssq_c, *out; int layer;
     __device__ __forceinline__ void operator()(EPI_ARGS) const {
         const int pn = u.pn, row0 = u.pm * 256 + wr * 64 + fr, cw = wc * 32 + 8 * fq;
         const bool samp = u.pm >= 128;
@@ -254,7 +263,7 @@
                 float* op = samp ? out + O_CKV_S + ((size_t)layer * MS + (row - MP)) * 256 : out + O_CKV_P + ((size_t)layer * MP + row) * 256;
 #pragma unroll
                 for (int bj = 0; bj < 2; ++bj) { const f32x4 a = acc[ai][bj][m][0], b = acc[ai][bj][m][1]; ss += (a[0] * a[0] + a[1] * a[1]) + (a[2] * a[2] + a[3] * a[3]) + (b[0] * b[0] + b[1] * b[1]) + (b[2] * b[2] + b[3] * b[3]);
-                    *(f32x4*)(op + bj * 128 + cw) = a; *(f32x4*)(op + bj * 128 + cw + 4) = b; }
+                    *(f32x4*)(op + bj * 128 + cw) = a; *(f32x4*)(op + bj * 128 + cw + 4) = b; *(u32x4*)(CKVB + (size_t)row * 256 + bj * 128 + cw) = pack8(a, b); }
                 ss += __shfl_xor(ss, 16); ss += __shfl_xor(ss, 32);
                 if (fq == 0) ssq_c[(size_t)row * 4 + wc] = ss; }
         } else if (pn == 4) {
@@ -307,6 +316,73 @@
                     a = (f32x4){r[0], r[1], r[2], r[3]}; b = (f32x4){r[4], r[5], r[6], r[7]}; }
                 *(u32x4*)(Q + (size_t)row * 768 + col0 + bj * 128) = pack8(a, b); } }
     } };
+#define XB_TMO      128
+#define XB_XCNT(j)  (256  + 64 * (j))
+#define XB_XSUB(j)  (1280 + 64 * (j))
+#define XB_XGEN(j)  (2304 + 64 * (j))
+#define XB_TOP      3328
+#define XB_TOPGEN   3392
+#define XCD_BAR_WORDS 3456
+#define XB_SPIN_CAP (1u << 18)
+
+__device__ __forceinline__ unsigned xb_ld(unsigned* p)              { return __hip_atomic_load(p, __ATOMIC_RELAXED, __HIP_MEMORY_SCOPE_AGENT); }
+__device__ __forceinline__ unsigned xb_add(unsigned* p, unsigned v) { return __hip_atomic_fetch_add(p, v, __ATOMIC_RELAXED, __HIP_MEMORY_SCOPE_AGENT); }
+__device__ __forceinline__ unsigned xb_xcc_id() { return (unsigned)__builtin_amdgcn_s_getreg((3 << 11) | 20) & 0xFu; }
+#define XB_SPIN(cond, bar) do { unsigned _sp = 0; while (cond) { __builtin_amdgcn_s_sleep(1); \
+    if ((++_sp & 255u) == 0u) { if (xb_ld(&(bar)[XB_TMO])) break; if (_sp > XB_SPIN_CAP) { atomicAdd(&(bar)[XB_TMO], 1u); break; } } } } while (0)
+
+struct XcdBarrier {
+    unsigned* bar; unsigned x;
+    volatile LAS unsigned* st;
+};
+
+__device__ __forceinline__ XcdBarrier xcd_barrier_post(unsigned* bar, volatile LAS unsigned* st) {
+    XcdBarrier b; b.bar = bar; b.x = xb_xcc_id(); b.st = st;
+    if (threadIdx.x == 0) (void)xb_add(&bar[XB_XCNT(b.x)], 1u);
+    return b;
+}
+__device__ __forceinline__ void xcd_barrier_complete(unsigned* bar, unsigned x, unsigned& nloc, unsigned& nx) {
+    const unsigned G = gridDim.x * gridDim.y * gridDim.z;
+    unsigned sum, cnt, mine, sp = 0u;
+    for (;;) {
+        sum = 0u; cnt = 0u; mine = 0u;
+#pragma unroll
+        for (unsigned j = 0; j < 16; ++j) { const unsigned c = xb_ld(&bar[XB_XCNT(j)]); sum += c; cnt += (c > 0u) ? 1u : 0u; mine = (j == x) ? c : mine; }
+        if (sum == G) break;
+        __builtin_amdgcn_s_sleep(1);
+        if ((++sp & 255u) == 0u) { if (xb_ld(&bar[XB_TMO])) break; if (sp > XB_SPIN_CAP) { atomicAdd(&bar[XB_TMO], 1u); break; } }
+    }
+    nloc = mine > 0u ? mine : 1u; nx = cnt > 0u ? cnt : 1u;
+}
+
+__device__ __forceinline__ void xcd_barrier(const XcdBarrier& b) {
+    asm volatile("s_waitcnt vmcnt(0)" ::: "memory");
+    __syncthreads();
+    if (threadIdx.x == 0) {
+        unsigned* bar = b.bar;
+        __builtin_amdgcn_s_waitcnt(0);
+        unsigned nloc = b.st[0], nx = b.st[1];
+        if (nloc == 0u) { xcd_barrier_complete(bar, b.x, nloc, nx); b.st[0] = nloc; b.st[1] = nx; }
+        const unsigned old = xb_add(&bar[XB_XSUB(b.x)], 1u);
+        const unsigned gen = old / nloc;
+        if (old + 1u == (gen + 1u) * nloc) {
+            __builtin_amdgcn_fence(__ATOMIC_RELEASE, "agent");
+            asm volatile("s_waitcnt vmcnt(0)" ::: "memory");
+            const unsigned og = xb_add(&bar[XB_TOP], 1u);
+            const unsigned tg = og / nx;
+            if (og + 1u == (tg + 1u) * nx) xb_add(&bar[XB_TOPGEN], 1u);
+            else XB_SPIN(xb_ld(&bar[XB_TOPGEN]) == tg, bar);
+            __builtin_amdgcn_fence(__ATOMIC_ACQUIRE, "agent");
+            xb_add(&bar[XB_XGEN(b.x)], 1u);
+            asm volatile("s_waitcnt vmcnt(0)" ::: "memory");
+        } else {
+            XB_SPIN(xb_ld(&bar[XB_XGEN(b.x)]) == gen, bar);
+            __builtin_amdgcn_fence(__ATOMIC_ACQUIRE, "agent");
+            asm volatile("s_waitcnt vmcnt(0)" ::: "memory");
+        }
+    }
+    __syncthreads();
+}
 
 #define LDS_WAIT() asm volatile("s_waitcnt lgkmcnt(0)" ::: "memory")
 __device__ __forceinline__ void t_item(const float* src, int ldn, int K, int k0, int cbase, bool ilv, const float* kscale, bf16_t* dst, int n0, LAS float* scr, int lane) {
@@ -326,49 +402,55 @@
     LDS_WAIT(); asm volatile("" ::: "memory");
 }
 struct Params { const float* in[26]; float* out; unsigned char* ws; };
-
-__device__ __forceinline__ void convert_phase(const Params& P, int l, LAS unsigned char* lds, int G) {
+typedef const Params __attribute__((address_space(4)))* KP;
+__device__ __forceinline__ KP kp_get() { KP p = (KP)__builtin_amdgcn_kernarg_segment_ptr(); asm volatile("" : "+s"(p)); return p; }
+#define PIN(i) (kp_get()->in[i])
+
+__device__ __forceinline__ void convert_phase(int l, LAS unsigned char* lds, int G) {
+    unsigned char* const ws0 = kp_get()->ws; unsigned char* wsw = ws0 + (size_t)(l & 1) * WSZ;
     int tid_ = threadIdx.x; asm volatile("" : "+v"(tid_)); const int tid = tid_, lane = tid & 63, wave = tid >> 6;
     LAS float* scr = (LAS float*)(lds + wave * 8448);
     const int gw = blockIdx.x * 8 + wave, NGW = G * 8;
-    unsigned char* ws = P.ws;
+    unsigned char* ws = ws0;
     constexpr int I_W1 = 16 * 176, I_W2 = 44 * 32, I_WIN = 16 * 152, I_WUQ = 12 * 24, I_WUK = 4 * 16, I_WP = 8 * 32, I_WO = 16 * 32;
-    constexpr int NITEMS = 2 * (I_W1 + I_W2) + I_WIN + I_WUQ + 2 * I_WUK + 2 * I_WP + I_WO;
+    constexpr int NITEMS = 2 * (I_W1 + I_W2) + I_WIN + I_WUQ + 4 * I_WUK + 2 * I_WP + I_WO;
     for (int it = gw; it < NITEMS; it += NGW) {
         int r = it;
 #pragma unroll
         for (int f = 0; f < 2; ++f) {
             if (r >= 0 && r < I_W1) { const int kb = r / 176, nb = r % 176, n0 = nb * 32, t = n0 >> 8, j = n0 & 255; const int cb = j < 128 ? 128 * t + j : DFF + 128 * t + (j - 128);
-                t_item(P.in[f ? 22 : 8] + (size_t)l * 1024 * 5632, 5632, 1024, kb * 64, cb, false, nullptr, (bf16_t*)(ws + (f ? WS_W1B : WS_W1A)), n0, scr, lane); r = -1; }
+                t_item(PIN(f ? 22 : 8) + (size_t)l * 1024 * 5632, 5632, 1024, kb * 64, cb, false, nullptr, (bf16_t*)(wsw + (f ? WS_W1B : WS_W1A)), n0, scr, lane); r = -1; }
             if (r >= 0) r -= I_W1;
             if (r >= 0 && r < I_W2) { const int kb = r / 32, nb = r % 32;
-                t_item(P.in[f ? 23 : 9] + (size_t)l * 2816 * 1024, 1024, 2816, kb * 64, nb * 32, false, nullptr, (bf16_t*)(ws + (f ? WS_W2B : WS_W2A)), nb * 32, scr, lane); r = -1; }
+                t_item(PIN(f ? 23 : 9) + (size_t)l * 2816 * 1024, 1024, 2816, kb * 64, nb * 32, false, nullptr, (bf16_t*)(wsw + (f ? WS_W2B : WS_W2A)), nb * 32, scr, lane); r = -1; }
             if (r >= 0) r -= I_W2;
         }
         if (r < 0) continue;
         if (r < I_WIN) { const int kb = r / 152, nb = r % 152, n0 = nb * 32; int cb; bool il = false;
             if (n0 < 1024) cb = n0; else if (n0 == 1024) { cb = 1024; il = true; } else if (n0 < 1280) cb = -1; else cb = n0 - 1280 + 1056;
-            t_item(P.in[10] + (size_t)l * 1024 * INC, INC, 1024, kb * 64, cb, il, nullptr, (bf16_t*)(ws + WS_WIN), n0, scr, lane); continue; } r -= I_WIN;
+            t_item(PIN(10) + (size_t)l * 1024 * INC, INC, 1024, kb * 64, cb, il, nullptr, (bf16_t*)(wsw + WS_WIN), n0, scr, lane); continue; } r -= I_WIN;
         if (r < I_WUQ) { const int kb = r / 24, nb = r % 24;
-            t_item(P.in[12] + (size_t)l * 768 * 768, 768, 768, kb * 64, nb * 32, (nb % 3) == 2, P.in[11] + l * 768, (bf16_t*)(ws + WS_WUQ), nb * 32, scr, lane); continue; } r -= I_WUQ;
-        if (r < I_WUK) { const int kb = r / 16, nb = r % 16; t_item(P.in[14] + (size_t)l * 256 * 512, 512, 256, kb * 64, nb * 32, false, nullptr, (bf16_t*)(ws + WS_WUKV), nb * 32, scr, lane); continue; } r -= I_WUK;
-        if (r < I_WUK) { const int kb = r / 16, nb = r % 16; t_item(P.in[15] + (size_t)l * 256 * 512, 512, 256, kb * 64, nb * 32, false, nullptr, (bf16_t*)(ws + WS_WUKV), 512 + nb * 32, scr, lane); continue; } r -= I_WUK;
-        if (r < I_WP) { const int kb = r / 32, nb = r % 32; t_item(P.in[17] + (size_t)l * 512 * 1024, 1024, 512, kb * 64, nb * 32, false, nullptr, (bf16_t*)(ws + WS_WPA), nb * 32, scr, lane); continue; } r -= I_WP;
-        if (r < I_WP) { const int kb = r / 32, nb = r % 32; t_item(P.in[18] + (size_t)l * 512 * 1024, 1024, 512, kb * 64, nb * 32, false, nullptr, (bf16_t*)(ws + WS_WPB), nb * 32, scr, lane); continue; } r -= I_WP;
-        { const int kb = r / 32, nb = r % 32; t_item(P.in[19] + (size_t)l * 1024 * 1024, 1024, 1024, kb * 64, nb * 32, false, nullptr, (bf16_t*)(ws + WS_WOUT), nb * 32, scr, lane); }
+            t_item(PIN(12) + (size_t)l * 768 * 768, 768, 768, kb * 64, nb * 32, (nb % 3) == 2, PIN(11) + l * 768, (bf16_t*)(wsw + WS_WUQ), nb * 32, scr, lane); continue; } r -= I_WUQ;
+        if (r < I_WUK) { const int kb = r / 16, nb = r % 16; t_item(PIN(14) + (size_t)l * 256 * 512, 512, 256, kb * 64, nb * 32, false, nullptr, (bf16_t*)(wsw + WS_WUKV), nb * 32, scr, lane); continue; } r -= I_WUK;
+        if (r < I_WUK) { const int kb = r / 16, nb = r % 16; t_item(PIN(15) + (size_t)l * 256 * 512, 512, 256, kb * 64, nb * 32, false, nullptr, (bf16_t*)(wsw + WS_WUKV), 512 + nb * 32, scr, lane); continue; } r -= I_WUK;
+        if (r < I_WUK) { const int kb = r / 16, nb = r % 16; t_item(PIN(14) + (size_t)l * 256 * 512, 512, 256, kb * 64, nb * 32, false, PIN(13) + l * 256, (bf16_t*)(wsw + WS_WUKVG), nb * 32, scr, lane); continue; } r -= I_WUK;
+        if (r < I_WUK) { const int kb = r / 16, nb = r % 16; t_item(PIN(15) + (size_t)l * 256 * 512, 512, 256, kb * 64, nb * 32, false, PIN(13) + l * 256, (bf16_t*)(wsw + WS_WUKVG), 512 + nb * 32, scr, lane); continue; } r -= I_WUK;
+        if (r < I_WP) { const int kb = r / 32, nb = r % 32; t_item(PIN(17) + (size_t)l * 512 * 1024, 1024, 512, kb * 64, nb * 32, false, nullptr, (bf16_t*)(wsw + WS_WPA), nb * 32, scr, lane); continue; } r -= I_WP;
+        if (r < I_WP) { const int kb = r / 32, nb = r % 32; t_item(PIN(18) + (size_t)l * 512 * 1024, 1024, 512, kb * 64, nb * 32, false, nullptr, (bf16_t*)(wsw + WS_WPB), nb * 32, scr, lane); continue; } r -= I_WP;
+        { const int kb = r / 32, nb = r % 32; t_item(PIN(19) + (size_t)l * 1024 * 1024, 1024, 1024, kb * 64, nb * 32, false, nullptr, (bf16_t*)(wsw + WS_WOUT), nb * 32, scr, lane); }
     }
     const size_t gt = (size_t)blockIdx.x * 512 + tid, NT = (size_t)G * 512;
-    { const f32x4* s = (const f32x4*)(P.in[2] + (size_t)l * MC * 256); u32x2* d = (u32x2*)((bf16_t*)(ws + WS_CKVB) + (size_t)M * 256);
+    { const f32x4* s = (const f32x4*)(PIN(2) + (size_t)l * MC * 256); u32x2* d = (u32x2*)((bf16_t*)(ws + WS_CKVB) + (size_t)M * 256);
       for (size_t i = gt; i < (size_t)MC * 64; i += NT) { const f32x4 v = s[i]; d[i] = (u32x2){cvtpk(v[0], v[1]), cvtpk(v[2], v[3])}; } }
-    { const f32x4* s = (const f32x4*)(P.in[4] + (size_t)l * 4096 * 512); u32x2* d = (u32x2*)((bf16_t*)(ws + WS_KB) + (size_t)M * 512);
+    { const f32x4* s = (const f32x4*)(PIN(4) + (size_t)l * 4096 * 512); u32x2* d = (u32x2*)((bf16_t*)(ws + WS_KB) + (size_t)M * 512);
       for (size_t i = gt; i < (size_t)4096 * 128; i += NT) { const f32x4 v = s[i]; d[i] = (u32x2){cvtpk(v[0], v[1]), cvtpk(v[2], v[3])}; } }
-    { const f32x4* s = (const f32x4*)(P.in[5] + (size_t)l * 4096 * 512); u32x2* d = (u32x2*)((bf16_t*)(ws + WS_VB) + (size_t)M * 512);
+    { const f32x4* s = (const f32x4*)(PIN(5) + (size_t)l * 4096 * 512); u32x2* d = (u32x2*)((bf16_t*)(ws + WS_VB) + (size_t)M * 512);
       for (size_t i = gt; i < (size_t)4096 * 128; i += NT) { const f32x4 v = s[i]; d[i] = (u32x2){cvtpk(v[0], v[1]), cvtpk(v[2], v[3])}; } }
-    { const float* s = P.in[3] + (size_t)l * MC * 32; bf16_t* d = (bf16_t*)(ws + WS_KR) + (size_t)M * 32;
+    { const float* s = PIN(3) + (size_t)l * MC * 32; bf16_t* d = (bf16_t*)(ws + WS_KR) + (size_t)M * 32;
       for (size_t i = gt; i < (size_t)MC * 4; i += NT) { const size_t row = i >> 2; const int c = (int)(i & 3); const f32x4 a = *(const f32x4*)(s + row * 32 + 4 * c), b = *(const f32x4*)(s + row * 32 + 16 + 4 * c);
           *(u32x4*)(d + row * 32 + 8 * c) = (u32x4){cvtpk(a[0], b[0]), cvtpk(a[1], b[1]), cvtpk(a[2], b[2]), cvtpk(a[3], b[3])}; } }
     if (l == 0) {
-        f32x4* X = (f32x4*)P.out; u32x2* XB = (u32x2*)(ws + WS_XB); const f32x4* xp = (const f32x4*)P.in[0]; const f32x4* xs = (const f32x4*)P.in[1];
+        f32x4* X = (f32x4*)kp_get()->out; u32x2* XB = (u32x2*)(ws + WS_XB); const f32x4* xp = (const f32x4*)PIN(0); const f32x4* xs = (const f32x4*)PIN(1);
         for (size_t i = gt; i < (size_t)M * 256; i += NT) { const f32x4 v = i < (size_t)MP * 256 ? xp[i] : xs[i - (size_t)MP * 256]; X[i] = v; XB[i] = (u32x2){cvtpk(v[0], v[1]), cvtpk(v[2], v[3])}; }
     }
 }
@@ -378,32 +460,31 @@
     for (int o = 1; o < 64; o <<= 1) v += __shfl_xor(v, o);
     return v;
 }
-__device__ __forceinline__ void ln_phase(float* X, bf16_t* XB, const float* g, const float* b, int G) {
+__device__ __forceinline__ void ln_phase(const float* X, const bf16_t*, const float* g, const float* b, int G, float* XO, bf16_t* XBO) {
     int tid_ = threadIdx.x; asm volatile("" : "+v"(tid_)); const int lane = tid_ & 63, gw = blockIdx.x * 8 + (tid_ >> 6), NGW = G * 8;
     f32x4 gv[4], bv[4];
 #pragma unroll
     for (int j = 0; j < 4; ++j) { gv[j] = ((const f32x4*)g)[lane + 64 * j]; bv[j] = ((const f32x4*)b)[lane + 64 * j]; }
     for (int m = gw; m < M; m += NGW) {
-        f32x4* xr = (f32x4*)(X + (size_t)m * D) + lane; f32x4 v[4]; float s = 0.f;
+        const f32x4* xr = (const f32x4*)(X + (size_t)m * D) + lane; f32x4* xo = (f32x4*)(XO + (size_t)m * D) + lane; f32x4 v[4]; float s = 0.f;
 #pragma unroll
         for (int j = 0; j < 4; ++j) { v[j] = xr[64 * j]; s += (v[j][0] + v[j][1]) + (v[j][2] + v[j][3]); }
         const float mean = wave_sum(s) * (1.f / D); float s2 = 0.f;
 #pragma unroll
         for (int j = 0; j < 4; ++j) { v[j] = v[j] - mean; s2 += (v[j][0] * v[j][0] + v[j][1] * v[j][1]) + (v[j][2] * v[j][2] + v[j][3] * v[j][3]); }
         const float rstd = 1.f / sqrtf(wave_sum(s2) * (1.f / D) + EPS);
-        u32x2* o8 = (u32x2*)(XB + (size_t)m * D) + lane;
-#pragma unroll
-        for (int j = 0; j < 4; ++j) { const f32x4 y = v[j] * rstd * gv[j] + bv[j]; xr[64 * j] = y; o8[64 * j] = (u32x2){cvtpk(y[0], y[1]), cvtpk(y[2], y[3])}; }
-    }
-}
-__device__ __forceinline__ void ckv_phase(float* out, int l, const float* ssq_c, const float* g, bf16_t* CKVB, int G) {
+        u32x2* o8 = (u32x2*)(XBO + (size_t)m * D) + lane;
+#pragma unroll
+        for (int j = 0; j < 4; ++j) { const f32x4 y = v[j] * rstd * gv[j] + bv[j]; xo[64 * j] = y; o8[64 * j] = (u32x2){cvtpk(y[0], y[1]), cvtpk(y[2], y[3])}; }
+    }
+}
+__device__ __forceinline__ void ckv_phase(float* out, int l, const float* ssq_c, const float* g, int G) {
     int tid_ = threadIdx.x; asm volatile("" : "+v"(tid_)); const int lane = tid_ & 63, gw = blockIdx.x * 8 + (tid_ >> 6), NGW = G * 8;
     const f32x4 gv = ((const f32x4*)g)[lane];
     for (int m = gw; m < M; m += NGW) {
         float* op = m >= MP ? out + O_CKV_S + ((size_t)l * MS + (m - MP)) * 256 : out + O_CKV_P + ((size_t)l * MP + m) * 256;
         const f32x4 sp = *(const f32x4*)(ssq_c + (size_t)m * 4); const float rstd = __builtin_amdgcn_rsqf(((sp[0] + sp[1]) + (sp[2] + sp[3])) * (1.f / 256.f) + EPS);
         f32x4 v = ((f32x4*)op)[lane]; v = v * rstd * gv; ((f32x4*)op)[lane] = v;
-        ((u32x2*)(CKVB + (size_t)m * 256))[lane] = (u32x2){cvtpk(v[0], v[1]), cvtpk(v[2], v[3])};
     }
 }
 
@@ -532,6 +613,18 @@
     }
 }
 }
+#ifndef PROBE_ATT
+#define PROBE_ATT 0
+#endif
+#ifndef PROBE_UP
+#define PROBE_UP 0
+#endif
+#ifndef PROBE_SYNC
+#define PROBE_SYNC 0
+#endif
+#ifndef PROBE_LN
+#define PROBE_LN 0
+#endif
 #ifndef PHMASK
 #define PHMASK 0xFFFFFF
 #endif
@@ -545,74 +638,53 @@
     LAS unsigned char* lds = (LAS unsigned char*)lds_raw;
     cg::grid_group grid = cg::this_grid();
     const int G = gridDim.x;
-    unsigned char* ws = P.ws; float* X = P.out;
+    unsigned char* ws = kp_get()->ws; float* X = kp_get()->out;
     bf16_t* XB = (bf16_t*)(ws + WS_XB); bf16_t* H = (bf16_t*)(ws + WS_H);
     float* ssq_q = (float*)(ws + WS_SSQQ); float* ssq_c = (float*)(ws + WS_SSQC);
     unsigned* ctl = (unsigned*)(ws + WS_CTL);
-    for (int l = 0; l < DEPTH; ++l) {
-#if (PHMASK >> 0) & 1
-        convert_phase(P, l, lds, G);
-#endif
-        grid.sync();
-#if (PHMASK >> 1) & 1
-        PH_GEMM(EpiSwiglu, true, XB, ws + WS_W1A, M, 5632, 1024, H);
-#endif
-        grid.sync();
-#if (PHMASK >> 2) & 1
-        PH_GEMM(EpiResid, true, H, ws + WS_W2A, M, 1024, DFF, X, 0.5f);
-#endif
-        grid.sync();
-#if (PHMASK >> 3) & 1
-        ln_phase(X, XB, P.in[6] + l * D, P.in[7] + l * D, G);
-#endif
-        grid.sync();
-#if (PHMASK >> 4) & 1
-        PH_GEMM(EpiWin, true, XB, ws + WS_WIN, M, NIN, 1024, (bf16_t*)(ws + WS_ZQ), (bf16_t*)(ws + WS_KR), (bf16_t*)(ws + WS_QB), (bf16_t*)(ws + WS_KB), (bf16_t*)(ws + WS_VB),
-                (bf16_t*)(ws + WS_GA), (bf16_t*)(ws + WS_GB), ssq_q, ssq_c, P.out, l);
-#endif
-        grid.sync();
-#if (PHMASK >> 5) & 1
-        ckv_phase(P.out, l, ssq_c, P.in[13] + l * 256, (bf16_t*)(ws + WS_CKVB), G);
-#endif
-        grid.sync();
-#if (PHMASK >> 6) & 1
-        PH_GEMM(EpiQ, true, ws + WS_ZQ, ws + WS_WUQ, M, 768, 768, (bf16_t*)(ws + WS_Q), ssq_q);
-#endif
-#if (PHMASK >> 7) & 1
-        PH_GEMM(EpiPlain, true, ws + WS_CKVB, ws + WS_WUKV, MALL, 1024, 256, (bf16_t*)(ws + WS_KNV), 1024);
-#endif
-        grid.sync();
-#if (PHMASK >> 8) & 1
-        att::phase(ws, P.in[16] + (size_t)l * 8 * 257, ctl + 64 * l, lds);
-#endif
-        grid.sync();
-#if (PHMASK >> 9) & 1
-        PH_GEMM(EpiGate<0>, true, ws + WS_ZQ  , ws + WS_WPA, M, 1024, 512, (bf16_t*)(ws + WS_GA), nullptr);
-#endif
-#if (PHMASK >> 10) & 1
-        PH_GEMM(EpiGate<1>, true, ws + WS_OB, ws + WS_WPB, M, 1024, 512, (bf16_t*)(ws + WS_GA), (const bf16_t*)(ws + WS_GB));
-#endif
-        grid.sync();
-#if (PHMASK >> 11) & 1
-        PH_GEMM(EpiResid, true, ws + WS_GA, ws + WS_WOUT, M, 1024, 1024, X, 1.0f);
-#endif
-        grid.sync();
-#if (PHMASK >> 12) & 1
-        ln_phase(X, XB, P.in[20] + l * D, P.in[21] + l * D, G);
-#endif
-        grid.sync();
-#if (PHMASK >> 13) & 1
-        PH_GEMM(EpiSwiglu, true, XB, ws + WS_W1B, M, 5632, 1024, H);
-#endif
-        grid.sync();
-#if (PHMASK >> 14) & 1
-        PH_GEMM(EpiResid, true, H, ws + WS_W2B, M, 1024, DFF, X, 0.5f);
-#endif
-        grid.sync();
-#if (PHMASK >> 15) & 1
-        ln_phase(X, XB, P.in[24] + l * D, P.in[25] + l * D, G);
-#endif
-        grid.sync();
+    volatile LAS unsigned* MISC = (volatile LAS unsigned*)(lds + LDS_BYTES - 64);
+    if (threadIdx.x < 16) MISC[threadIdx.x] = 0u;
+    __syncthreads();
+    XcdBarrier bar = xcd_barrier_post(ctl + 4096, MISC);
+    grid.sync();
+#define GSYNC() xcd_barrier(bar)
+    for (int l = 0; l <= DEPTH; ++l) {
+        if (l > 0) ln_phase(X, XB, PIN(24) + (l - 1) * D, PIN(25) + (l - 1) * D, G, X, XB);
+        if (l < DEPTH) convert_phase(l, lds, G);
+        GSYNC();
+        if (l == DEPTH) break;
+        unsigned char* wsw = ws + (size_t)(l & 1) * WSZ;
+        PH_GEMM(EpiPlain, true, ws + WS_CKVB + (size_t)M * 256 * 2, wsw + WS_WUKV, MC, 1024, 256, (bf16_t*)(ws + WS_KNV) + (size_t)M * 1024, 1024);
+        PH_GEMM(EpiSwiglu, true, XB, wsw + WS_W1A, M, 5632, 1024, H);
+        for (int rep_ = 0; rep_ < PROBE_UP; ++rep_) { GSYNC(); PH_GEMM(EpiSwiglu, true, XB, wsw + WS_W1A, M, 5632, 1024, H); }
+        GSYNC();
+        PH_GEMM(EpiResid, true, H, wsw + WS_W2A, M, 1024, DFF, X, 0.5f);
+        GSYNC();
+        for (int rep_ = 0; rep_ < PROBE_LN; ++rep_) { ln_phase(X, XB, PIN(6) + l * D, PIN(7) + l * D, G, (float*)(ws + WS_H), (bf16_t*)(ws + WS_H + (size_t)M * D * 4)); GSYNC(); }
+        ln_phase(X, XB, PIN(6) + l * D, PIN(7) + l * D, G, X, XB);
+        for (int rep_ = 0; rep_ < PROBE_SYNC; ++rep_) GSYNC();
+        GSYNC();
+        PH_GEMM(EpiWin, true, XB, wsw + WS_WIN, M, NIN, 1024, (bf16_t*)(ws + WS_ZQ), (bf16_t*)(ws + WS_KR), (bf16_t*)(ws + WS_QB), (bf16_t*)(ws + WS_KB), (bf16_t*)(ws + WS_VB),
+                (bf16_t*)(ws + WS_GA), (bf16_t*)(ws + WS_GB), (bf16_t*)(ws + WS_CKVB), ssq_q, ssq_c, X, l);
+        GSYNC();
+        ckv_phase(X, l, ssq_c, PIN(13) + l * 256, G);
+        PH_GEMM(EpiQ, true, ws + WS_ZQ, wsw + WS_WUQ, M, 768, 768, (bf16_t*)(ws + WS_Q), ssq_q);
+        PH_GEMM(EpiPlainRstd, true, ws + WS_CKVB, wsw + WS_WUKVG, M, 1024, 256, (bf16_t*)(ws + WS_KNV), ssq_c);
+        GSYNC();
+        att::phase(ws, PIN(16) + (size_t)l * 8 * 257, ctl + 64 * l, lds);
+        for (int rep_ = 0; rep_ < PROBE_ATT; ++rep_) { GSYNC(); att::phase(ws, PIN(16) + (size_t)l * 8 * 257, ctl + 64 * l + 16 * (rep_ + 1), lds); }
+        GSYNC();
+        PH_GEMM(EpiGate<0>, true, ws + WS_ZQ  , wsw + WS_WPA, M, 1024, 512, (bf16_t*)(ws + WS_GA), nullptr);
+        PH_GEMM(EpiGate<1>, true, ws + WS_OB, wsw + WS_WPB, M, 1024, 512, (bf16_t*)(ws + WS_GA), (const bf16_t*)(ws + WS_GB));
+        GSYNC();
+        PH_GEMM(EpiResid, true, ws + WS_GA, wsw + WS_WOUT, M, 1024, 1024, X, 1.0f);
+        GSYNC();
+        ln_phase(X, XB, PIN(20) + l * D, PIN(21) + l * D, G, X, XB);
+        GSYNC();
+        PH_GEMM(EpiSwiglu, true, XB, wsw + WS_W1B, M, 5632, 1024, H);
+        GSYNC();
+        PH_GEMM(EpiResid, true, H, wsw + WS_W2B, M, 1024, DFF, X, 0.5f);
+        GSYNC();
     }
 }
 
@@ -621,14 +693,14 @@
     if (grid == 0) {
         if (n_in != 26 || (size_t)out_size != O_END || ws_size < WS_END) { fprintf(stderr, "kernel_launch: unexpected sizes: n_in %d out %d (want %zu) ws %zu (need %zu)\n", n_in, out_size, (size_t)O_END, ws_size, (size_t)WS_END); grid = -1; return; }
         int dev = 0, cus = 0, per_cu = 0;
-        hipGetDevice(&dev); hipDeviceGetAttribute(&cus, hipDeviceAttributeMultiprocessorCount, dev);
+        (void)hipGetDevice(&dev); (void)hipDeviceGetAttribute(&cus, hipDeviceAttributeMultiprocessorCount, dev);
         if (hipFuncSetAttribute((const void*)fwd_megakernel, hipFuncAttributeMaxDynamicSharedMemorySize, LDS_BYTES) != hipSuccess) { fprintf(stderr, "kernel_launch: hipFuncSetAttribute failed\n"); grid = -1; return; }
         if (hipOccupancyMaxActiveBlocksPerMultiprocessor(&per_cu, (const void*)fwd_megakernel, 512, LDS_BYTES) != hipSuccess || per_cu < 1) { fprintf(stderr, "kernel_launch: occupancy query says %d\n", per_cu); per_cu = 1; }
         (void)hipGetLastError();
         grid = cus * per_cu;
     }
     if (grid < 0) return;
-    hipMemsetAsync((char*)d_ws + WS_CTL, 0, 4096, stream);
+    (void)hipMemsetAsync((char*)d_ws + WS_CTL, 0, 65536, stream);
     Params p{};
     for (int i = 0; i < 26; ++i) p.in[i] = (const float*)d_in[i];
     p.out = (float*)d_out; p.ws = (unsigned char*)d_ws;
```

Result: faster. 9.943 ms (-9.7%).
